# Kernel tuning notes

Hardware: AMD Instinct MI355X
Metric: run time of the kernel (lower is better)

Reference implementation:

```python
"""Hybrid autoregressive decoder trunk, DEPTH layers, pre-RMSNorm residual blocks.

Even layers: one combined input projection feeds two parallel head groups,
  HGRN2 gated linear recurrence with state expansion (4 heads) and
  RetNet multi-scale retention (4 heads). Both run in chunkwise-recurrent form.
  Their head outputs are concatenated into one output projection.
Odd layers: native sparse attention (NSA) with compressed-block, selected-block
  top-k (gathered) and sliding-window branches, each with its own K/V, mixed by
  sigmoid gates, ALiBi distance penalty on every branch.
Every layer: SwiGLU FFN. Final RMSNorm.

Input x: (BATCH, SEQ, D_MODEL) float32. Output: (BATCH, SEQ, D_MODEL).
"""
import jax, jax.numpy as jnp
from jax import lax
import numpy as np

D_MODEL = 1024
BATCH = 4
SEQ = 8192
DEPTH = 2

HGRN_HEADS = 4
HGRN_DK = D_MODEL // (2 * HGRN_HEADS)
HGRN_DV = D_MODEL // (2 * HGRN_HEADS)
RET_HEADS = 4
RET_DK = D_MODEL // (2 * RET_HEADS)
RET_DV = D_MODEL // (2 * RET_HEADS)
LIN_CHUNK = 64
EVEN_COLS = [HGRN_HEADS * HGRN_DK, HGRN_HEADS * HGRN_DK, HGRN_HEADS * HGRN_DV, HGRN_HEADS * HGRN_DV,
             RET_HEADS * RET_DK, RET_HEADS * RET_DK, RET_HEADS * RET_DV, RET_HEADS * RET_DV]
EVEN_MIX_OUT = HGRN_HEADS * HGRN_DV + RET_HEADS * RET_DV

NSA_HD = 64
NSA_HEADS = D_MODEL // NSA_HD
NSA_KV_GROUPS = 2
CMP_BLOCK = 32
CMP_STRIDE = 16
SLC_BLOCK = 64
SLC_TOPN = 16
WINDOW = 512
Q_BLOCK = 128
KVW = NSA_KV_GROUPS * NSA_HD
ODD_COLS = [NSA_HEADS * NSA_HD, KVW, KVW, KVW, KVW, KVW, KVW, 3 * NSA_HEADS]

FFN_HIDDEN = ((8 * D_MODEL // 3 + 255) // 256) * 256
N_EVEN = (DEPTH + 1) // 2
N_ODD = DEPTH // 2
RMS_EPS = 1e-6
NEG_INF = -1e30
FORCE_SCORE = 1e9


def rmsnorm(x, g):
    xf = x.astype(jnp.float32)
    y = xf * lax.rsqrt(jnp.mean(xf * xf, axis=-1, keepdims=True) + RMS_EPS)
    return (y * g.astype(jnp.float32)).astype(x.dtype)


def split_cols(a, sizes):
    return jnp.split(a, np.cumsum(sizes)[:-1].tolist(), axis=-1)


def to_chunks(a, c):
    b, t, h, d = a.shape
    return a.reshape(b, t // c, c, h, d).transpose(1, 0, 3, 2, 4)


def from_chunks(a):
    n, b, h, c, d = a.shape
    return a.transpose(1, 0, 3, 2, 4).reshape(b, n * c, h, d)


def hgrn2_chunked(q, k, v, log_f):
    """S_t = diag(f_t) S_{t-1} + k_t v_t^T, o_t = S_t^T q_t; q,k,log_f [B,T,H,dk], v [B,T,H,dv]."""
    b_, t_, h_, dk = q.shape
    dv = v.shape[-1]
    c = LIN_CHUNK
    causal = jnp.tril(jnp.ones((c, c), dtype=bool))[:, :, None]

    def step(state, inp):
        qi, ki, vi, gi = inp
        cum = jnp.cumsum(gi, axis=2)
        diff = cum[:, :, :, None, :] - cum[:, :, None, :, :]
        decay = jnp.exp(jnp.where(causal, diff, NEG_INF))
        attn = jnp.einsum('bhid,bhjd,bhijd->bhij', qi, ki, decay)
        out = jnp.einsum('bhij,bhjv->bhiv', attn, vi) + jnp.einsum('bhid,bhdv->bhiv', qi * jnp.exp(cum), state)
        last = cum[:, :, -1:, :]
        state = jnp.exp(last[:, :, 0, :])[..., None] * state + jnp.einsum('bhjd,bhjv->bhdv', ki * jnp.exp(last - cum), vi)
        return state, out

    s0 = jnp.zeros((b_, h_, dk, dv), jnp.float32)
    xs = tuple(to_chunks(a.astype(jnp.float32), c) for a in (q, k, v, log_f))
    _, o = lax.scan(step, s0, xs)
    return from_chunks(o)


def retention_chunked(q, k, v, log_gamma):
    """RetNet chunkwise retention with per-head scalar decay gamma_h; q,k [B,T,H,dk], v [B,T,H,dv]."""
    b_, t_, h_, dk = q.shape
    dv = v.shape[-1]
    c = LIN_CHUNK
    pos = jnp.arange(c, dtype=jnp.float32)
    rel = pos[:, None] - pos[None, :]
    decay = jnp.where(rel[None] >= 0, jnp.exp(jnp.maximum(rel, 0.0)[None] * log_gamma[:, None, None]), 0.0)
    q_decay = jnp.exp((pos + 1.0)[None, :] * log_gamma[:, None])[..., None]
    k_decay = jnp.exp((c - 1.0 - pos)[None, :] * log_gamma[:, None])[..., None]
    chunk_decay = jnp.exp(c * log_gamma)[:, None, None]

    def step(state, inp):
        qi, ki, vi = inp
        attn = jnp.einsum('bhid,bhjd->bhij', qi, ki) * decay
        out = jnp.einsum('bhij,bhjv->bhiv', attn, vi) + jnp.einsum('bhid,bhdv->bhiv', qi * q_decay, state)
        state = chunk_decay * state + jnp.einsum('bhjd,bhjv->bhdv', ki * k_decay, vi)
        return state, out

    s0 = jnp.zeros((b_, h_, dk, dv), jnp.float32)
    xs = tuple(to_chunks(a.astype(jnp.float32), c) for a in (q, k, v))
    _, o = lax.scan(step, s0, xs)
    return from_chunks(o)


def even_mixer(h, w_in, lower_bound, hgrn_norm, ret_norm, w_out):
    b_, t_, _ = h.shape
    hq, hf, hi, hg, rq, rk, rv, rg = split_cols(h @ w_in, EVEN_COLS)
    heads = lambda a, n: a.reshape(b_, t_, n, -1)
    f = lower_bound + (1.0 - lower_bound) * jax.nn.sigmoid(hf.astype(jnp.float32))
    o_h = hgrn2_chunked(heads(jax.nn.silu(hq), HGRN_HEADS), heads(1.0 - f, HGRN_HEADS),
                        heads(hi, HGRN_HEADS), heads(jnp.log(f), HGRN_HEADS))
    o_h = rmsnorm(o_h, hgrn_norm) * jax.nn.silu(heads(hg, HGRN_HEADS).astype(jnp.float32))
    log_gamma = jnp.log(1.0 - jnp.exp2(-5.0 - jnp.arange(RET_HEADS, dtype=jnp.float32)))
    o_r = retention_chunked(heads(rq, RET_HEADS), heads(rk, RET_HEADS) * (RET_DK ** -0.5),
                            heads(rv, RET_HEADS), log_gamma)
    o_r = rmsnorm(o_r, ret_norm) * jax.nn.silu(heads(rg, RET_HEADS).astype(jnp.float32))
    o = jnp.concatenate([o_h.reshape(b_, t_, -1), o_r.reshape(b_, t_, -1)], axis=-1)
    return o.astype(h.dtype) @ w_out


def alibi_slopes(n):
    return jnp.exp2(-8.0 * jnp.arange(1, n + 1, dtype=jnp.float32) / n)


def compress_blocks(k, pos_emb, w1, w2):
    """k [B,T,G,d] -> [B,NC,G,d]; block i covers positions [i*STRIDE, i*STRIDE + CMP_BLOCK)."""
    b_, t_, g_, d = k.shape
    r = CMP_BLOCK // CMP_STRIDE
    ch = k.reshape(b_, t_ // CMP_STRIDE, CMP_STRIDE, g_, d)
    nc = t_ // CMP_STRIDE - r + 1
    blocks = jnp.concatenate([ch[:, j:j + nc] for j in range(r)], axis=2)
    blocks = blocks + pos_emb[None, None, :, None, :]
    flat = blocks.transpose(0, 1, 3, 2, 4).reshape(b_, nc, g_, CMP_BLOCK * d)
    return jax.nn.silu(flat @ w1) @ w2


def cmp_to_slc_overlap(nc, ns):
    c0 = jnp.arange(nc) * CMP_STRIDE
    s0 = jnp.arange(ns) * SLC_BLOCK
    lo = jnp.maximum(c0[:, None], s0[None, :])
    hi = jnp.minimum(c0[:, None] + CMP_BLOCK, s0[None, :] + SLC_BLOCK)
    return (jnp.maximum(hi - lo, 0) / CMP_BLOCK).astype(jnp.float32)


def odd_mixer(h, w_in, cmp_pos_k, cmp_pos_v, cmp_w1_k, cmp_w2_k, cmp_w1_v, cmp_w2_v, w_out):
    b_, t_, _ = h.shape
    H, G, d = NSA_HEADS, NSA_KV_GROUPS, NSA_HD
    R = H // G
    q, kc, vc, ks, vs, kw, vw, gl = split_cols(h @ w_in, ODD_COLS)
    q = q.reshape(b_, t_, H, d) * (d ** -0.5)
    kvh = lambda a: a.reshape(b_, t_, G, d)
    k_cmp = compress_blocks(kvh(kc), cmp_pos_k, cmp_w1_k, cmp_w2_k)
    v_cmp = compress_blocks(kvh(vc), cmp_pos_v, cmp_w1_v, cmp_w2_v)
    nc = k_cmp.shape[1]
    ns = t_ // SLC_BLOCK
    n_sel = min(SLC_TOPN, ns)
    overlap = cmp_to_slc_overlap(nc, ns)
    c_end = jnp.arange(nc) * CMP_STRIDE + CMP_BLOCK - 1
    k_sb = kvh(ks).reshape(b_, ns, SLC_BLOCK, G, d).transpose(0, 3, 1, 2, 4)
    v_sb = kvh(vs).reshape(b_, ns, SLC_BLOCK, G, d).transpose(0, 3, 1, 2, 4)
    kw_pad = jnp.pad(kvh(kw), ((0, 0), (WINDOW, 0), (0, 0), (0, 0)))
    vw_pad = jnp.pad(kvh(vw), ((0, 0), (WINDOW, 0), (0, 0), (0, 0)))
    slopes = alibi_slopes(H).reshape(G, R)
    gates = jax.nn.sigmoid(gl.astype(jnp.float32)).reshape(b_, t_, H, 3)
    gather = jax.vmap(jax.vmap(lambda tbl, ix: tbl[ix]))
    nq = t_ // Q_BLOCK
    f32 = jnp.float32

    def block(args):
        n, qb, gb = args
        qg = qb.reshape(b_, Q_BLOCK, G, R, d)
        t = n * Q_BLOCK + jnp.arange(Q_BLOCK)
        s_c = jnp.einsum('bqgrd,bcgd->bgrqc', qg, k_cmp, preferred_element_type=f32)
        dist_c = (t[:, None] - c_end[None, :]).astype(f32)
        valid_c = dist_c >= 0
        s_c = jnp.where(valid_c, s_c - slopes[None, :, :, None, None] * dist_c, NEG_INF)
        p_c = jax.nn.softmax(s_c, axis=-1) * valid_c
        o_c = jnp.einsum('bgrqc,bcgd->bqgrd', p_c, v_cmp.astype(f32))
        p_slc = jnp.einsum('bgrqc,cj->bgqj', p_c, overlap)
        qblk = t // SLC_BLOCK
        js = jnp.arange(ns)
        forced = (js[None, :] == 0) | (js[None, :] == qblk[:, None]) | (js[None, :] == qblk[:, None] - 1)
        allowed = js[None, :] <= qblk[:, None]
        score = jnp.where(forced, FORCE_SCORE, jnp.where(allowed, p_slc, NEG_INF))
        _, idx = lax.top_k(score, n_sel)
        kg = gather(k_sb, idx)
        vg = gather(v_sb, idx)
        s_s = jnp.einsum('bqgrd,bgqnld->bgrqnl', qg, kg, preferred_element_type=f32)
        spos = idx[..., None] * SLC_BLOCK + jnp.arange(SLC_BLOCK)
        dist_s = (t[None, None, :, None, None] - spos).astype(f32)[:, :, None]
        s_s = jnp.where(dist_s >= 0, s_s - slopes[None, :, :, None, None, None] * dist_s, NEG_INF)
        p_s = jax.nn.softmax(s_s.reshape(b_, G, R, Q_BLOCK, -1), axis=-1).reshape(s_s.shape)
        o_s = jnp.einsum('bgrqnl,bgqnld->bqgrd', p_s, vg.astype(f32))
        kwb = lax.dynamic_slice_in_dim(kw_pad, n * Q_BLOCK, WINDOW + Q_BLOCK, axis=1)
        vwb = lax.dynamic_slice_in_dim(vw_pad, n * Q_BLOCK, WINDOW + Q_BLOCK, axis=1)
        wpos = n * Q_BLOCK - WINDOW + jnp.arange(WINDOW + Q_BLOCK)
        dist_w = t[:, None] - wpos[None, :]
        valid_w = (dist_w >= 0) & (dist_w < WINDOW) & (wpos[None, :] >= 0)
        s_w = jnp.einsum('bqgrd,bkgd->bgrqk', qg, kwb, preferred_element_type=f32)
        s_w = jnp.where(valid_w, s_w - slopes[None, :, :, None, None] * dist_w.astype(f32), NEG_INF)
        p_w = jax.nn.softmax(s_w, axis=-1)
        o_w = jnp.einsum('bgrqk,bkgd->bqgrd', p_w, vwb.astype(f32))
        g5 = gb.reshape(b_, Q_BLOCK, G, R, 3)
        o = g5[..., 0:1] * o_c + g5[..., 1:2] * o_s + g5[..., 2:3] * o_w
        return o.reshape(b_, Q_BLOCK, H * d)

    qblocks = q.reshape(b_, nq, Q_BLOCK, H, d).transpose(1, 0, 2, 3, 4)
    gblocks = gates.reshape(b_, nq, Q_BLOCK, H, 3).transpose(1, 0, 2, 3, 4)
    out = lax.map(block, (jnp.arange(nq), qblocks, gblocks))
    out = out.transpose(1, 0, 2, 3).reshape(b_, t_, H * d)
    return out.astype(h.dtype) @ w_out


def swiglu(h, w_gate_up, w_down):
    g, u = jnp.split(h @ w_gate_up, 2, axis=-1)
    return (jax.nn.silu(g) * u) @ w_down


def setup_inputs(seed: int = 0) -> dict:
    key = jax.random.key(seed)
    ks = jax.random.split(key, 20)
    f32 = jnp.float32
    w = lambda k, shape, fan_in: jax.random.normal(k, shape, f32) * (fan_in ** -0.5)
    gain = lambda k, shape: 1.0 + 0.02 * jax.random.normal(k, shape, f32)
    even_in = sum(EVEN_COLS)
    odd_in = sum(ODD_COLS)
    return {
        'x': jax.random.normal(ks[0], (BATCH, SEQ, D_MODEL), f32),
        'mix_norm': gain(ks[1], (DEPTH, D_MODEL)),
        'ffn_norm': gain(ks[2], (DEPTH, D_MODEL)),
        'final_norm': gain(ks[3], (D_MODEL,)),
        'even_w_in': w(ks[4], (N_EVEN, D_MODEL, even_in), D_MODEL),
        'hgrn_lower_bounds': 0.1 * jax.random.normal(ks[5], (N_EVEN + 1, HGRN_HEADS * HGRN_DK), f32),
        'hgrn_out_norm': gain(ks[6], (N_EVEN, HGRN_DV)),
        'ret_out_norm': gain(ks[7], (N_EVEN, RET_DV)),
        'even_w_out': w(ks[8], (N_EVEN, EVEN_MIX_OUT, D_MODEL), EVEN_MIX_OUT),
        'odd_w_in': w(ks[9], (N_ODD, D_MODEL, odd_in), D_MODEL),
        'cmp_pos_k': 0.1 * jax.random.normal(ks[10], (N_ODD, CMP_BLOCK, NSA_HD), f32),
        'cmp_pos_v': 0.1 * jax.random.normal(ks[11], (N_ODD, CMP_BLOCK, NSA_HD), f32),
        'cmp_w1_k': w(ks[12], (N_ODD, CMP_BLOCK * NSA_HD, NSA_HD), CMP_BLOCK * NSA_HD),
        'cmp_w2_k': w(ks[13], (N_ODD, NSA_HD, NSA_HD), NSA_HD),
        'cmp_w1_v': w(ks[14], (N_ODD, CMP_BLOCK * NSA_HD, NSA_HD), CMP_BLOCK * NSA_HD),
        'cmp_w2_v': w(ks[15], (N_ODD, NSA_HD, NSA_HD), NSA_HD),
        'odd_w_out': w(ks[16], (N_ODD, NSA_HEADS * NSA_HD, D_MODEL), NSA_HEADS * NSA_HD),
        'ffn_w_gate_up': w(ks[17], (DEPTH, D_MODEL, 2 * FFN_HIDDEN), D_MODEL),
        'ffn_w_down': w(ks[18], (DEPTH, FFN_HIDDEN, D_MODEL), FFN_HIDDEN),
    }


def reference(x, mix_norm, ffn_norm, final_norm, even_w_in, hgrn_lower_bounds, hgrn_out_norm,
              ret_out_norm, even_w_out, odd_w_in, cmp_pos_k, cmp_pos_v, cmp_w1_k, cmp_w2_k,
              cmp_w1_v, cmp_w2_v, odd_w_out, ffn_w_gate_up, ffn_w_down):
    lb_all = jnp.cumsum(jax.nn.softmax(hgrn_lower_bounds.astype(jnp.float32), axis=0), axis=0)
    h = x
    for layer in range(DEPTH):
        hn = rmsnorm(h, mix_norm[layer])
        if layer % 2 == 0:
            e = layer // 2
            h = h + even_mixer(hn, even_w_in[e], lb_all[e], hgrn_out_norm[e], ret_out_norm[e], even_w_out[e])
        else:
            o = layer // 2
            h = h + odd_mixer(hn, odd_w_in[o], cmp_pos_k[o], cmp_pos_v[o], cmp_w1_k[o], cmp_w2_k[o],
                              cmp_w1_v[o], cmp_w2_v[o], odd_w_out[o])
        h = h + swiglu(rmsnorm(h, ffn_norm[layer]), ffn_w_gate_up[layer], ffn_w_down[layer])
    return rmsnorm(h, final_norm)
```

## Files before the change

### kernel.hip

```cpp
#include <hip/hip_runtime.h>
#include <hip/hip_cooperative_groups.h>
#include <cstdio>
#include <cstdint>
namespace cg = cooperative_groups;
namespace pg8 {
#define PG8_LAS __attribute__((address_space(3)))
typedef unsigned short bf16_t;
typedef short bf16x8 __attribute__((ext_vector_type(8)));
typedef float f32x4 __attribute__((ext_vector_type(4)));
typedef unsigned u32x4 __attribute__((ext_vector_type(4)));
constexpr int BM = 256, BK = 64, HALF = 128, HTB = HALF * BK * 2  , STAGE_BYTES = 8 * HTB, NXCD = 8, WGM = 8;

__host__ __device__ __forceinline__ int lds_byte(int r, int c) { const int st = (r >> 4) * 2 + (c >> 5), rr = r & 15, cc = c & 31, ob = rr * 64 + cc * 2; return st * 1024 + (ob ^ (((ob >> 9) & 1) << 5)); }
__host__ __device__ __forceinline__ void stage_rc(int b, int& R, int& C) { const int st = b / 1024, sb = b % 1024, swz = sb ^ (((sb >> 9) & 1) << 5); R = (st >> 1) * 16 + swz / 64; C = (st & 1) * 32 + (swz % 64) / 2; }
__host__ __device__ __forceinline__ int perm32(int rho) { const int n = rho >> 4, i = rho & 15; return 8 * (i >> 2) + 4 * n + (i & 3); }

struct Unit { int pm, pn; };
struct Gemm { const bf16_t* A; const bf16_t* Bt; int M, N, K; };

struct StaticOrder {
    int nM, nN, nwg, G, c;
    __host__ __device__ void init(int M, int N, int G_, int c_) { nM = M / BM; nN = N / BM; nwg = nM * nN; G = G_; c = c_; }
    __host__ __device__ bool next(int i, Unit& u) const {
        const long L = (long)i * G + c; if (L >= nwg) return false;
        int wgid = (int)L; { const int q = nwg / NXCD, r = nwg % NXCD, xcd = wgid % NXCD, off = wgid / NXCD; wgid = (xcd < r ? xcd * (q + 1) : r * (q + 1) + (xcd - r) * q) + off; }
        const int nig = WGM * nN, gid = wgid / nig, fm = gid * WGM, gsz = (nM - fm) < WGM ? (nM - fm) : WGM;
        u.pm = fm + ((wgid % nig) % gsz); u.pn = (wgid % nig) / gsz; return true;
    }
    __device__ __forceinline__ void a_ready(const Unit&) const {}
    __device__ __forceinline__ void done(const Unit&) const {}
};

__device__ __forceinline__ unsigned cvt_pk_bf16(float lo, float hi) { unsigned r; asm volatile("v_cvt_pk_bf16_f32 %0, %1, %2" : "=v"(r) : "v"(lo), "v"(hi)); return r; }
template <class Epi, class Sched, bool ALIGN_EPI = false, bool SP2 = false>
__device__ __forceinline__ void gemm_phase(PG8_LAS unsigned char* lds, const Gemm g, const Sched& S, const Epi& E) {
    const int tid = threadIdx.x, wid = __builtin_amdgcn_readfirstlane(tid >> 6), lane = tid & 63, wr = wid >> 2, wc = wid & 3, fr = lane & 15, fq = lane >> 4;
    const int K = g.K, nt = K / BK;
    unsigned voffA[2], voffB[2];
#pragma unroll
    for (int i = 0; i < 2; ++i) { int R, C; stage_rc(tid * 16 + i * 8192, R, C); const int Rb = Epi::PERM ? ((R & ~31) + perm32(R & 31)) : R;
        voffA[i] = (unsigned)(R * K + C) * 2u; voffB[i] = (unsigned)(Rb * K + C) * 2u; }
    const size_t kstep = (size_t)(BK * 2);
    const size_t hstep = (size_t)HALF * K * 2;
    const size_t tstep = 2 * hstep;
    const unsigned ldsw = (unsigned)wid * 1024u;
    const int aoff = lds_byte(wr * 64 + fr, fq * 8), boff = lds_byte(wc * 32 + fr, fq * 8);
#define PG8_SA(b, h) (((b) * 2 + (h)) * HTB)
#define PG8_SB(b, h) ((4 + (b) * 2 + (h)) * HTB)
#define PG8_STAGE(bufoff, gbase, voff) do { _Pragma("unroll") for (int _i = 0; _i < 2; ++_i) \
        __builtin_amdgcn_global_load_lds((const unsigned*)((const char*)(gbase) + (voff)[_i]), (PG8_LAS unsigned*)(lds + (bufoff) + ldsw + _i * 8192), 16, 0, 0); } while (0)
#define PG8_LDA(dst, b, h) do { _Pragma("unroll") for (int m = 0; m < 4; ++m) _Pragma("unroll") for (int k = 0; k < 2; ++k) dst[m][k] = *(const PG8_LAS bf16x8*)(lds + PG8_SA(b, h) + aoff + m * 2048 + k * 1024); } while (0)
#define PG8_LDB(dst, b, h) do { _Pragma("unroll") for (int n = 0; n < 2; ++n) _Pragma("unroll") for (int k = 0; k < 2; ++k) dst[n][k] = *(const PG8_LAS bf16x8*)(lds + PG8_SB(b, h) + boff + n * 2048 + k * 1024); } while (0)
#define PG8_MMA(ai, bj, At, Bt) do { __builtin_amdgcn_s_setprio(1); _Pragma("unroll") for (int m = 0; m < 4; ++m) _Pragma("unroll") for (int n = 0; n < 2; ++n) _Pragma("unroll") for (int k = 0; k < 2; ++k) \
        acc[ai][bj][m][n] = __builtin_amdgcn_mfma_f32_16x16x32_bf16(Bt[n][k], At[m][k], acc[ai][bj][m][n], 0, 0, 0); __builtin_amdgcn_s_setprio(0); } while (0)
#define PG8_WAIT_V(n) asm volatile("s_waitcnt vmcnt(" #n ")" ::: "memory")
#define PG8_WAIT_L(n) asm volatile("s_waitcnt lgkmcnt(" #n ")" ::: "memory")
#define PG8_BAR __builtin_amdgcn_s_barrier()
#define PG8_SCHED __builtin_amdgcn_sched_barrier(0)
    Unit cur, nxt; int ui = 0;
    if (!S.next(0, cur)) return;
    f32x4 acc[2][2][4][2];
#pragma unroll
    for (int a = 0; a < 2; ++a)
#pragma unroll
        for (int b = 0; b < 2; ++b)
#pragma unroll
            for (int m = 0; m < 4; ++m)
#pragma unroll
                for (int n = 0; n < 2; ++n) acc[a][b][m][n] = (f32x4){0.f, 0.f, 0.f, 0.f};
    bf16x8 At[4][2], B0[2][2], B1[2][2];
    const char* cA = (const char*)g.A + (size_t)cur.pm * tstep; const char* cB = (const char*)g.Bt + (size_t)cur.pn * tstep;
    S.a_ready(cur);
    if constexpr (SP2) {
        PG8_STAGE(PG8_SB(0, 0), cB, voffB); PG8_STAGE(PG8_SB(0, 1), cB + hstep, voffB); PG8_STAGE(PG8_SA(0, 0), cA, voffA); PG8_STAGE(PG8_SA(0, 1), cA + hstep, voffA);
        if (wr == 1) PG8_BAR;
        PG8_WAIT_V(2); PG8_BAR;
        PG8_STAGE(PG8_SB(1, 0), cB + kstep, voffB); PG8_STAGE(PG8_SA(1, 0), cA + kstep, voffA); PG8_STAGE(PG8_SB(1, 1), cB + hstep + kstep, voffB);
        PG8_WAIT_V(6); PG8_BAR;
    } else {
        PG8_STAGE(PG8_SB(0, 0), cB, voffB); PG8_STAGE(PG8_SA(0, 0), cA, voffA); PG8_STAGE(PG8_SB(0, 1), cB + hstep, voffB); PG8_STAGE(PG8_SA(0, 1), cA + hstep, voffA);
        if (wr == 1) PG8_BAR;
        PG8_WAIT_V(4); PG8_BAR;
        PG8_STAGE(PG8_SB(1, 0), cB + kstep, voffB); PG8_STAGE(PG8_SA(1, 0), cA + kstep, voffA); PG8_STAGE(PG8_SB(1, 1), cB + hstep + kstep, voffB);
        PG8_WAIT_V(6); PG8_BAR;
    }
    for (;;) {
        const bool has_next = S.next(ui + 1, nxt);
        const char* nA = has_next ? (const char*)g.A + (size_t)nxt.pm * tstep : cA; const char* nB = has_next ? (const char*)g.Bt + (size_t)nxt.pn * tstep : cB;
        for (int t = 0; t < nt; t += 2) {
            const bool last = (t == nt - 2);
            const char* a1 = cA + (size_t)(t + 1) * kstep;
            const char* a2 = last ? nA : cA + (size_t)(t + 2) * kstep; const char* b2 = last ? nB : cB + (size_t)(t + 2) * kstep;
            const char* a3 = a2 + kstep; const char* b3 = b2 + kstep;
            if (last && has_next) S.a_ready(nxt);
            if constexpr (SP2) {
            PG8_LDB(B0, 0, 0); PG8_LDB(B1, 0, 1); PG8_SCHED; PG8_LDA(At, 0, 0); PG8_STAGE(PG8_SA(1, 1), a1 + hstep, voffA);
            PG8_WAIT_V(8); PG8_WAIT_L(0); PG8_BAR; PG8_MMA(0, 0, At, B0); PG8_MMA(0, 1, At, B1); PG8_BAR; PG8_SCHED;
            PG8_LDA(At, 0, 1); PG8_STAGE(PG8_SB(0, 0), b2, voffB); PG8_STAGE(PG8_SB(0, 1), b2 + hstep, voffB); PG8_STAGE(PG8_SA(0, 0), a2, voffA);
            PG8_WAIT_V(8); PG8_WAIT_L(0); PG8_BAR; PG8_MMA(1, 0, At, B0); PG8_MMA(1, 1, At, B1); PG8_BAR; PG8_SCHED;
            PG8_LDB(B0, 1, 0); PG8_LDB(B1, 1, 1); PG8_SCHED; PG8_LDA(At, 1, 0); PG8_STAGE(PG8_SA(0, 1), a2 + hstep, voffA);
            PG8_WAIT_V(8); PG8_WAIT_L(0); PG8_BAR; PG8_MMA(0, 0, At, B0); PG8_MMA(0, 1, At, B1); PG8_BAR; PG8_SCHED;
            PG8_LDA(At, 1, 1); PG8_STAGE(PG8_SB(1, 0), b3, voffB); PG8_STAGE(PG8_SB(1, 1), b3 + hstep, voffB); PG8_STAGE(PG8_SA(1, 0), a3, voffA);
            PG8_WAIT_V(8); PG8_WAIT_L(0); PG8_BAR; PG8_MMA(1, 0, At, B0); PG8_MMA(1, 1, At, B1); PG8_BAR; PG8_SCHED;
            } else {
            PG8_LDB(B0, 0, 0); PG8_SCHED; PG8_LDA(At, 0, 0); PG8_STAGE(PG8_SA(1, 1), a1 + hstep, voffA);
            PG8_WAIT_L(8); PG8_BAR; PG8_WAIT_L(0); PG8_MMA(0, 0, At, B0); PG8_BAR; PG8_SCHED;
            PG8_LDB(B1, 0, 1); PG8_STAGE(PG8_SB(0, 0), b2, voffB);
            PG8_BAR; PG8_WAIT_L(0); PG8_MMA(0, 1, At, B1); PG8_BAR;
            PG8_LDA(At, 0, 1); PG8_STAGE(PG8_SA(0, 0), a2, voffA);
            PG8_BAR; PG8_WAIT_L(0); PG8_MMA(1, 0, At, B0); PG8_BAR; PG8_SCHED;
            PG8_STAGE(PG8_SB(0, 1), b2 + hstep, voffB);
            PG8_WAIT_V(6); PG8_BAR; PG8_MMA(1, 1, At, B1); PG8_BAR;
            PG8_LDB(B0, 1, 0); PG8_SCHED; PG8_LDA(At, 1, 0); PG8_STAGE(PG8_SA(0, 1), a2 + hstep, voffA);
            PG8_WAIT_L(8); PG8_BAR; PG8_WAIT_L(0); PG8_MMA(0, 0, At, B0); PG8_BAR; PG8_SCHED;
            PG8_LDB(B1, 1, 1); PG8_STAGE(PG8_SB(1, 0), b3, voffB);
            PG8_BAR; PG8_WAIT_L(0); PG8_MMA(0, 1, At, B1); PG8_BAR;
            PG8_LDA(At, 1, 1); PG8_STAGE(PG8_SA(1, 0), a3, voffA);
            PG8_BAR; PG8_WAIT_L(0); PG8_MMA(1, 0, At, B0); PG8_BAR; PG8_SCHED;
            PG8_STAGE(PG8_SB(1, 1), b3 + hstep, voffB);
            PG8_WAIT_V(6); PG8_BAR; PG8_MMA(1, 1, At, B1); PG8_BAR;
            }
        }
        if constexpr (ALIGN_EPI) { if (wr == 0) PG8_BAR; }
        if constexpr (!Epi::AFTER_DRAIN) { E(acc, cur, wr, wc, fr, fq); S.done(cur); }
        if (!has_next) break;
#pragma unroll
        for (int a = 0; a < 2; ++a)
#pragma unroll
            for (int b = 0; b < 2; ++b)
#pragma unroll
                for (int m = 0; m < 4; ++m)
#pragma unroll
                    for (int n = 0; n < 2; ++n) acc[a][b][m][n] = (f32x4){0.f, 0.f, 0.f, 0.f};
        cur = nxt; cA = nA; cB = nB; ++ui;
        if constexpr (ALIGN_EPI) { if (wr == 1) PG8_BAR; }
    }
    PG8_WAIT_V(0);
    if constexpr (!ALIGN_EPI) { if (wr == 0) PG8_BAR; }
    PG8_BAR;
    if constexpr (Epi::AFTER_DRAIN) { E.fused(acc, cur, wr, wc, fr, fq, lds, wid, lane); S.done(cur); }
#undef PG8_SA
#undef PG8_SB
#undef PG8_STAGE
#undef PG8_LDA
#undef PG8_LDB
#undef PG8_MMA
#undef PG8_WAIT_V
#undef PG8_WAIT_L
#undef PG8_BAR
#undef PG8_SCHED
}
}
#define GAS __attribute__((address_space(1)))
#define LAS __attribute__((address_space(3)))
#define DI __device__ __forceinline__
typedef unsigned short bf16;
typedef short bf16x8 __attribute__((ext_vector_type(8)));
typedef short s16x4 __attribute__((ext_vector_type(4)));
typedef float f32x4 __attribute__((ext_vector_type(4)));
typedef float f32x2 __attribute__((ext_vector_type(2)));
typedef unsigned u32x4 __attribute__((ext_vector_type(4)));
typedef unsigned u32x2 __attribute__((ext_vector_type(2)));
typedef __bf16 bf16x2_t __attribute__((ext_vector_type(2)));
#define MFMA16(a, b, c) __builtin_amdgcn_mfma_f32_16x16x32_bf16((a), (b), (c), 0, 0, 0)

constexpr int NB = 4, T = 8192, D = 1024, M = NB * T, FF = 2816;
constexpr int EIN = 4096, OIN = 1840, OINP = 2048;
constexpr float RMS_EPS = 1e-6f, LOG2E = 1.4426950408889634f;
constexpr size_t MiB = 1u << 20;
constexpr size_t WS_EIN = 0, WS_EOUT = 8 * MiB, WS_OIN = 10 * MiB, WS_OOUT = 14 * MiB, WS_GU = 16 * MiB, WS_DN = 38 * MiB;
constexpr size_t WS_W1K = 49 * MiB, WS_W1V = WS_W1K + 256 * 1024, WS_W2K = WS_W1V + 256 * 1024, WS_W2V = WS_W2K + 8192;
constexpr size_t WS_CTL = 56 * MiB, CTL_BYTES = 16384, WS_RS = 57 * MiB;
constexpr size_t WS_DEC = 52 * MiB, WS_KCMP = 54 * MiB, WS_VCMPT = WS_KCMP + 512 * 1024;
constexpr size_t WS_Y = 64 * MiB;
constexpr size_t WS_VST = 192 * MiB, WS_VWT = 200 * MiB, WS_HB = 240 * MiB;
constexpr size_t WS_HN = 320 * MiB, WS_ST = 384 * MiB, WS_END = 512 * MiB;
constexpr size_t GU_STRIDE = (size_t)2 * FF * D, DN_STRIDE = (size_t)D * FF;
constexpr int LDS_BYTES = 163840;

DI unsigned pk2(float lo, float hi) { f32x2 v = {lo, hi}; return __builtin_bit_cast(unsigned, __builtin_convertvector(v, bf16x2_t)); }
DI bf16 f2bf(float f) { return (bf16)(pk2(f, 0.f) & 0xffffu); }
DI float bf2f(bf16 x) { return __uint_as_float(((unsigned)x) << 16); }
DI float bflo(unsigned w) { return __uint_as_float(w << 16); }
DI float bfhi(unsigned w) { return __uint_as_float(w & 0xffff0000u); }
DI float wave_sum(float v) {
#pragma unroll
    for (int o = 1; o < 64; o <<= 1) v += __shfl_xor(v, o);
    return v;
}
DI float ex2(float x) { return __builtin_amdgcn_exp2f(x); }
DI float sigmoidf_(float x) { return __builtin_amdgcn_rcpf(1.0f + __expf(-x)); }
DI float siluf_(float x) { return x * __builtin_amdgcn_rcpf(1.0f + __expf(-x)); }

DI float rowscale(const float* rs, int row, int fq) {
    const f32x4 p = *(const f32x4*)(rs + (size_t)row * 16 + 4 * fq);
    float s = (p.x + p.y) + (p.z + p.w); s += __shfl_xor(s, 16); s += __shfl_xor(s, 32);
    return rsqrtf(s * (1.f / D) + RMS_EPS);
}
struct EpiStore {
    static constexpr bool PERM = true, AFTER_DRAIN = false;
    bf16* O; int ldc; const float* rs;
    DI void operator()(const pg8::f32x4 (&acc)[2][2][4][2], const pg8::Unit& u, int wr, int wc, int fr, int fq) const {
        const int row0 = u.pm * 256 + wr * 64 + fr, col0 = u.pn * 256 + wc * 32 + 8 * fq;
#pragma unroll
        for (int ai = 0; ai < 2; ++ai)
#pragma unroll
            for (int m = 0; m < 4; ++m) { const int row = row0 + ai * 128 + m * 16; bf16* rowp = O + (size_t)row * ldc + col0;
                const float r = rs ? rowscale(rs, row, fq) : 1.f;
#pragma unroll
                for (int bj = 0; bj < 2; ++bj) { const pg8::f32x4 v0 = acc[ai][bj][m][0] * r, v1 = acc[ai][bj][m][1] * r;
                    u32x4 w; w.x = pk2(v0[0], v0[1]); w.y = pk2(v0[2], v0[3]); w.z = pk2(v1[0], v1[1]); w.w = pk2(v1[2], v1[3]);
                    *(u32x4*)(rowp + bj * 128) = w; } }
    }
};
struct EpiStoreLA {
    static constexpr bool PERM = true, AFTER_DRAIN = false;
    bf16* O;
    DI void operator()(const pg8::f32x4 (&acc)[2][2][4][2], const pg8::Unit& u, int wr, int wc, int fr, int fq) const {
        const int row0 = u.pm * 256 + wr * 64 + fr, col0 = u.pn * 256 + wc * 32 + 8 * fq;
#pragma unroll
        for (int ai = 0; ai < 2; ++ai)
#pragma unroll
            for (int m = 0; m < 4; ++m) { const int row = row0 + ai * 128 + m * 16; const int bb = row >> 13, n = (row >> 6) & 127, r = row & 63;
#pragma unroll
                for (int bj = 0; bj < 2; ++bj) { const int col = col0 + bj * 128; const int arr = (col >> 9) & 3, hh = ((col >> 11) << 2) | ((col >> 7) & 3), c = col & 127;
                    const pg8::f32x4 v0 = acc[ai][bj][m][0], v1 = acc[ai][bj][m][1];
                    u32x4 w; w.x = pk2(v0[0], v0[1]); w.y = pk2(v0[2], v0[3]); w.z = pk2(v1[0], v1[1]); w.w = pk2(v1[2], v1[3]);
                    *(u32x4*)(O + ((size_t)((((bb * 8 + hh) * 128 + n) * 4 + arr)) << 13) + r * 128 + c) = w; } }
    }
};
struct EpiSwiglu {
    static constexpr bool PERM = true, AFTER_DRAIN = false;
    bf16* O; const float* rs;
    DI void operator()(const pg8::f32x4 (&acc)[2][2][4][2], const pg8::Unit& u, int wr, int wc, int fr, int fq) const {
        const int row0 = u.pm * 256 + wr * 64 + fr, col0 = u.pn * 128 + wc * 32 + 8 * fq;
#pragma unroll
        for (int ai = 0; ai < 2; ++ai)
#pragma unroll
            for (int m = 0; m < 4; ++m) { const int row = row0 + ai * 128 + m * 16; bf16* rowp = O + (size_t)row * FF + col0;
                const float rsc = rowscale(rs, row, fq);
                float r[8];
#pragma unroll
                for (int n = 0; n < 2; ++n)
#pragma unroll
                    for (int e = 0; e < 4; ++e) { const float g = acc[ai][0][m][n][e] * rsc, up = acc[ai][1][m][n][e] * rsc; r[n * 4 + e] = g * __builtin_amdgcn_rcpf(1.0f + __expf(-g)) * up; }
                u32x4 w; w.x = pk2(r[0], r[1]); w.y = pk2(r[2], r[3]); w.z = pk2(r[4], r[5]); w.w = pk2(r[6], r[7]);
                *(u32x4*)rowp = w; }
    }
};
template <bool BASE_BF16, bool OUT_F32>
struct EpiResid {
    static constexpr bool PERM = false, AFTER_DRAIN = false;
    const float* basef; const bf16* baseh; float* out; bf16* hb; float* rs;
    DI void operator()(const pg8::f32x4 (&acc)[2][2][4][2], const pg8::Unit& u, int wr, int wc, int fr, int fq) const {
        const int row0 = u.pm * 256 + wr * 64 + fr, col0 = u.pn * 256 + wc * 32 + 4 * fq;
#pragma unroll
        for (int ai = 0; ai < 2; ++ai)
#pragma unroll
            for (int m = 0; m < 4; ++m) { const int row = row0 + ai * 128 + m * 16; const size_t off = (size_t)row * D + col0; float ss = 0.f;
#pragma unroll
                for (int bj = 0; bj < 2; ++bj)
#pragma unroll
                    for (int n = 0; n < 2; ++n) { const size_t o2 = off + bj * 128 + n * 16; const pg8::f32x4 a = acc[ai][bj][m][n];
                        f32x4 bs;
                        if (BASE_BF16) { const u32x2 bw = *(const u32x2*)(baseh + o2); bs = (f32x4){bflo(bw.x), bfhi(bw.x), bflo(bw.y), bfhi(bw.y)}; }
                        else bs = *(const f32x4*)(basef + o2);
                        f32x4 o; o.x = bs.x + a[0]; o.y = bs.y + a[1]; o.z = bs.z + a[2]; o.w = bs.w + a[3];
                        if (OUT_F32) *(f32x4*)(out + o2) = o;
                        else { u32x2 hw; hw.x = pk2(o.x, o.y); hw.y = pk2(o.z, o.w); *(u32x2*)(hb + o2) = hw; ss += (o.x * o.x + o.y * o.y) + (o.z * o.z + o.w * o.w); } }
                if (!OUT_F32) { ss += __shfl_xor(ss, 16); ss += __shfl_xor(ss, 32); if (fq == 0) rs[(size_t)row * 16 + u.pn * 4 + wc] = ss; } }
    }
};

DI void transpose_item(const float* W, int K, int N, int Npad, bf16* WT, int mode, LAS float* scr, int item, int lane, const float* gk = nullptr) {
    const int nblk = Npad / 32, kb = item / nblk, nb = item % nblk, k0 = 64 * kb, n0 = 32 * nb;
    const int nl = n0 + (lane & 31);
#pragma unroll 8
    for (int i = 0; i < 32; ++i) { const int kk = 2 * i + (lane >> 5); const float gv = gk ? gk[k0 + kk] : 1.f; scr[kk * 33 + (lane & 31)] = (nl < N) ? W[(size_t)(k0 + kk) * N + nl] * gv : 0.f; }
    asm volatile("s_waitcnt lgkmcnt(0)" ::: "memory");
    const int c = lane & 7;
    int drow0 = n0;
    if (mode == 1) { drow0 = (n0 < FF) ? (256 * (n0 >> 7) + (n0 & 127)) : (256 * ((n0 - FF) >> 7) + 128 + ((n0 - FF) & 127)); }
#pragma unroll
    for (int j = 0; j < 4; ++j) { const int n = (lane >> 3) + 8 * j; const LAS float* s = scr + (8 * c) * 33 + n;
        u32x4 o; o.x = pk2(s[0 * 33], s[1 * 33]); o.y = pk2(s[2 * 33], s[3 * 33]); o.z = pk2(s[4 * 33], s[5 * 33]); o.w = pk2(s[6 * 33], s[7 * 33]);
        *(u32x4*)(WT + (size_t)(drow0 + n) * K + k0 + 8 * c) = o; }
    asm volatile("s_waitcnt lgkmcnt(0)" ::: "memory");
}
DI void norm_rows_bf16(const float* h, const float* g, bf16* out, int gw, int ngw, int lane) {
    f32x4 gv[4];
#pragma unroll
    for (int j = 0; j < 4; ++j) gv[j] = *((const f32x4*)g + lane + 64 * j);
    for (int m0 = gw; m0 < M; m0 += 4 * ngw) {
        f32x4 v[4][4];
#pragma unroll
        for (int r = 0; r < 4; ++r) { const int m = m0 + r * ngw < M ? m0 + r * ngw : m0; const f32x4* xr = (const f32x4*)(h + (size_t)m * D) + lane;
#pragma unroll
            for (int j = 0; j < 4; ++j) v[r][j] = xr[64 * j]; }
#pragma unroll
        for (int r = 0; r < 4; ++r) { const int m = m0 + r * ngw; float s = 0.f;
#pragma unroll
            for (int j = 0; j < 4; ++j) s += (v[r][j].x * v[r][j].x + v[r][j].y * v[r][j].y) + (v[r][j].z * v[r][j].z + v[r][j].w * v[r][j].w);
            const float rr = rsqrtf(wave_sum(s) * (1.f / D) + RMS_EPS);
            if (m < M) { u32x2* o8 = (u32x2*)(out + (size_t)m * D) + lane;
#pragma unroll
                for (int j = 0; j < 4; ++j) { u32x2 w; w.x = pk2(v[r][j].x * rr * gv[j].x, v[r][j].y * rr * gv[j].y); w.y = pk2(v[r][j].z * rr * gv[j].z, v[r][j].w * rr * gv[j].w); o8[64 * j] = w; } } }
    }
}
DI void norm_final(const bf16* hb, const float* rs, const float* g, float* out, int gw, int ngw, int lane) {
    f32x4 gv[4];
#pragma unroll
    for (int j = 0; j < 4; ++j) gv[j] = *((const f32x4*)g + lane + 64 * j);
    for (int m0 = gw; m0 < M; m0 += 4 * ngw) {
        u32x2 v[4][4]; float pr[4];
#pragma unroll
        for (int r = 0; r < 4; ++r) { const int m = m0 + r * ngw < M ? m0 + r * ngw : m0; const u32x2* xr = (const u32x2*)(hb + (size_t)m * D) + lane;
#pragma unroll
            for (int j = 0; j < 4; ++j) v[r][j] = xr[64 * j];
            pr[r] = rs[(size_t)m * 16 + (lane & 15)]; }
#pragma unroll
        for (int r = 0; r < 4; ++r) { const int m = m0 + r * ngw; float s = pr[r];
            s += __shfl_xor(s, 1); s += __shfl_xor(s, 2); s += __shfl_xor(s, 4); s += __shfl_xor(s, 8);
            const float rr = rsqrtf(s * (1.f / D) + RMS_EPS);
            if (m < M) { f32x4* xo = (f32x4*)(out + (size_t)m * D) + lane;
#pragma unroll
                for (int j = 0; j < 4; ++j) { f32x4 o; o.x = bflo(v[r][j].x) * rr * gv[j].x; o.y = bfhi(v[r][j].x) * rr * gv[j].y; o.z = bflo(v[r][j].y) * rr * gv[j].z; o.w = bfhi(v[r][j].y) * rr * gv[j].w; xo[64 * j] = o; } } }
    }
}
typedef GAS unsigned gu32;
#define XB_TMO      128
#define XB_XCNT(j)  (256  + 64 * (j))
#define XB_XSUB(j)  (1280 + 64 * (j))
#define XB_XGEN(j)  (2304 + 64 * (j))
#define XB_TOP      3328
#define XB_TOPGEN   3392
#define XCD_BAR_WORDS 3456
#define XB_SPIN_CAP (1u << 18)

__device__ __forceinline__ unsigned xb_ld(unsigned* p)              { return __hip_atomic_load(p, __ATOMIC_RELAXED, __HIP_MEMORY_SCOPE_AGENT); }
__device__ __forceinline__ unsigned xb_add(unsigned* p, unsigned v) { return __hip_atomic_fetch_add(p, v, __ATOMIC_RELAXED, __HIP_MEMORY_SCOPE_AGENT); }
__device__ __forceinline__ unsigned xb_xcc_id() { return (unsigned)__builtin_amdgcn_s_getreg((3 << 11) | 20) & 0xFu; }
#define XB_SPIN(cond, bar) do { unsigned _sp = 0; while (cond) { __builtin_amdgcn_s_sleep(1); \
    if ((++_sp & 255u) == 0u) { if (xb_ld(&(bar)[XB_TMO])) break; if (_sp > XB_SPIN_CAP) { atomicAdd(&(bar)[XB_TMO], 1u); break; } } } } while (0)

struct XcdBarrier {
    unsigned* bar; unsigned x;
    volatile LAS unsigned* st;
};

__device__ __forceinline__ XcdBarrier xcd_barrier_post(unsigned* bar, volatile LAS unsigned* st) {
    XcdBarrier b; b.bar = bar; b.x = xb_xcc_id(); b.st = st;
    if (threadIdx.x == 0) (void)xb_add(&bar[XB_XCNT(b.x)], 1u);
    return b;
}
__device__ __forceinline__ void xcd_barrier_complete(unsigned* bar, unsigned x, unsigned& nloc, unsigned& nx) {
    const unsigned G = gridDim.x * gridDim.y * gridDim.z;
    unsigned sum, cnt, mine, sp = 0u;
    for (;;) {
        sum = 0u; cnt = 0u; mine = 0u;
#pragma unroll
        for (unsigned j = 0; j < 16; ++j) { const unsigned c = xb_ld(&bar[XB_XCNT(j)]); sum += c; cnt += (c > 0u) ? 1u : 0u; mine = (j == x) ? c : mine; }
        if (sum == G) break;
        __builtin_amdgcn_s_sleep(1);
        if ((++sp & 255u) == 0u) { if (xb_ld(&bar[XB_TMO])) break; if (sp > XB_SPIN_CAP) { atomicAdd(&bar[XB_TMO], 1u); break; } }
    }
    nloc = mine > 0u ? mine : 1u; nx = cnt > 0u ? cnt : 1u;
}

__device__ __forceinline__ void xcd_barrier(const XcdBarrier& b) {
    asm volatile("s_waitcnt vmcnt(0)" ::: "memory");
    __syncthreads();
    if (threadIdx.x == 0) {
        unsigned* bar = b.bar;
        __builtin_amdgcn_s_waitcnt(0);
        unsigned nloc = b.st[0], nx = b.st[1];
        if (nloc == 0u) { xcd_barrier_complete(bar, b.x, nloc, nx); b.st[0] = nloc; b.st[1] = nx; }
        const unsigned old = xb_add(&bar[XB_XSUB(b.x)], 1u);
        const unsigned gen = old / nloc;
        if (old + 1u == (gen + 1u) * nloc) {
            __builtin_amdgcn_fence(__ATOMIC_RELEASE, "agent");
            asm volatile("s_waitcnt vmcnt(0)" ::: "memory");
            const unsigned og = xb_add(&bar[XB_TOP], 1u);
            const unsigned tg = og / nx;
            if (og + 1u == (tg + 1u) * nx) xb_add(&bar[XB_TOPGEN], 1u);
            else XB_SPIN(xb_ld(&bar[XB_TOPGEN]) == tg, bar);
            __builtin_amdgcn_fence(__ATOMIC_ACQUIRE, "agent");
            xb_add(&bar[XB_XGEN(b.x)], 1u);
            asm volatile("s_waitcnt vmcnt(0)" ::: "memory");
        } else {
            XB_SPIN(xb_ld(&bar[XB_XGEN(b.x)]) == gen, bar);
            __builtin_amdgcn_fence(__ATOMIC_ACQUIRE, "agent");
            asm volatile("s_waitcnt vmcnt(0)" ::: "memory");
        }
    }
    __syncthreads();
}
constexpr int LA_UNITS = NB * 8 * 128;
constexpr int KT_LD = 72, QT_LD = 136;
#define LA_BAR() do { asm volatile("s_waitcnt lgkmcnt(0)" ::: "memory"); __builtin_amdgcn_s_barrier(); asm volatile("" ::: "memory"); } while (0)
struct LaRaw { unsigned f[16], qv[16], v[16]; float lba, lbb; };
DI void la_read_col(const LAS bf16* tile, int d, int rg, unsigned (&out)[16]) {
#pragma unroll
    for (int e = 0; e < 16; ++e) out[e] = tile[(16 * rg + e) * QT_LD + d];
}
template <bool WANT_Q>
DI void la_math(const LaRaw& R, int hh, float (&fd)[16], float (&kk)[16], float (&qq)[16]) {
    if (hh < 4) {
        const float mx = fmaxf(R.lba, R.lbb), ea = __expf(R.lba - mx), eb = __expf(R.lbb - mx), lbv = ea / (ea + eb);
#pragma unroll
        for (int e = 0; e < 16; ++e) { const float x = bf2f((bf16)R.f[e]); const float f = lbv + (1.f - lbv) * sigmoidf_(x); fd[e] = f; kk[e] = 1.f - f;
            if (WANT_Q) qq[e] = siluf_(bf2f((bf16)R.qv[e])); }
    } else {
        const int r = hh - 4; const float gam = 1.f - exp2f(-5.f - (float)r);
#pragma unroll
        for (int e = 0; e < 16; ++e) { fd[e] = gam; kk[e] = bf2f((bf16)R.f[e]) * 0.08838834764831845f; if (WANT_Q) qq[e] = bf2f((bf16)R.qv[e]); }
    }
}
DI void la_store_vt(const LaRaw& R, int d, int rg, LAS bf16* VT) {
    LAS u32x4* dst = (LAS u32x4*)(VT + d * KT_LD + 16 * rg);
    dst[0] = (u32x4){R.v[0] | (R.v[1] << 16), R.v[2] | (R.v[3] << 16), R.v[4] | (R.v[5] << 16), R.v[6] | (R.v[7] << 16)};
    dst[1] = (u32x4){R.v[8] | (R.v[9] << 16), R.v[10] | (R.v[11] << 16), R.v[12] | (R.v[13] << 16), R.v[14] | (R.v[15] << 16)};
}
#define LA_CH_LDS(base, ch) ((LAS u32x4*)((base) + ((ch) >> 4) * QT_LD + ((ch) & 15) * 8))
DI void la_state_phase(const bf16* Y0, const float* lbraw, bf16* ST, float* DEC, LAS unsigned char* lds) {
    LAS bf16* KT = (LAS bf16*)lds; LAS bf16* VT = KT + 128 * KT_LD; LAS float* tot = (LAS float*)(VT + 128 * KT_LD);
    LAS bf16* RF = KT; LAS bf16* RV = VT;
    const int tid = threadIdx.x, lane = tid & 63, w = tid >> 6, l15 = lane & 15, q = lane >> 4, d = tid & 127, rg = tid >> 7;
    u32x4 rf[2], rv[2]; float lba, lbb;
#define A1_FETCH(un) { const bf16* yb_ = Y0 + ((size_t)(un) << 15); const int li_ = ((((un) >> 7) & 3) << 7) + d; \
        _Pragma("unroll") for (int c_ = 0; c_ < 2; ++c_) { rf[c_] = *(const u32x4*)(yb_ + 8192 + (size_t)(tid + 512 * c_) * 8); rv[c_] = *(const u32x4*)(yb_ + 16384 + (size_t)(tid + 512 * c_) * 8); } \
        lba = lbraw[li_]; lbb = lbraw[512 + li_]; asm volatile("" ::: "memory"); }
#define A1_STORE() { _Pragma("unroll") for (int c_ = 0; c_ < 2; ++c_) { *LA_CH_LDS(RF, tid + 512 * c_) = rf[c_]; *LA_CH_LDS(RV, tid + 512 * c_) = rv[c_]; } }
    A1_FETCH(blockIdx.x)
    A1_STORE()
    LaRaw R; R.lba = lba; R.lbb = lbb;
    LA_BAR();
    for (int unit = blockIdx.x; unit < LA_UNITS; unit += gridDim.x) {
        const int hh = (unit >> 7) & 7;
        { const int nx = unit + (int)gridDim.x, un = nx < LA_UNITS ? nx : unit; A1_FETCH(un) }
        la_read_col(RF, d, rg, R.f); la_read_col(RV, d, rg, R.v);
        LA_BAR();
        float fd[16], kk[16], qq[16];
        la_math<false>(R, hh, fd, kk, qq);
        float run = 1.f;
#pragma unroll
        for (int e = 15; e >= 0; --e) { kk[e] *= run; run *= fd[e]; }
        tot[rg * 128 + d] = run;
        la_store_vt(R, d, rg, VT);
        LA_BAR();
        float post = 1.f, last = 1.f;
#pragma unroll
        for (int g2 = 0; g2 < 4; ++g2) { const float tv = tot[g2 * 128 + d]; if (g2 > rg) post *= tv; last *= tv; }
        unsigned wv[8];
#pragma unroll
        for (int e = 0; e < 8; ++e) wv[e] = pk2(kk[2 * e] * post, kk[2 * e + 1] * post);
        LAS u32x4* dst = (LAS u32x4*)(KT + d * KT_LD + 16 * rg);
        dst[0] = (u32x4){wv[0], wv[1], wv[2], wv[3]}; dst[1] = (u32x4){wv[4], wv[5], wv[6], wv[7]};
        if (rg == 0) DEC[(size_t)unit * 128 + d] = last;
        LA_BAR();
        f32x4 acc[8];
#pragma unroll
        for (int dt = 0; dt < 8; ++dt) acc[dt] = (f32x4){0.f, 0.f, 0.f, 0.f};
#pragma unroll
        for (int ks = 0; ks < 2; ++ks) { const bf16x8 bv = *(const LAS bf16x8*)(VT + (16 * w + l15) * KT_LD + 32 * ks + 8 * q);
#pragma unroll
            for (int dt = 0; dt < 8; ++dt) { const bf16x8 ak = *(const LAS bf16x8*)(KT + (16 * dt + l15) * KT_LD + 32 * ks + 8 * q); acc[dt] = MFMA16(ak, bv, acc[dt]); } }
        bf16* so = ST + (size_t)unit * 16384 + (16 * w + l15) * 128 + 4 * q;
#pragma unroll
        for (int dt = 0; dt < 8; ++dt) { u32x2 o; o.x = pk2(acc[dt][0], acc[dt][1]); o.y = pk2(acc[dt][2], acc[dt][3]); *(u32x2*)(so + 16 * dt) = o; }
        LA_BAR();
        A1_STORE()
        R.lba = lba; R.lbb = lbb;
        LA_BAR();
    }
#undef A1_FETCH
#undef A1_STORE
}
DI void la_scan_phase(bf16* ST, const float* DEC) {
    const int gid = blockIdx.x * 512 + threadIdx.x, nth = gridDim.x * 512;
    for (int wk = gid; wk < 32 * 4096; wk += nth) {
        const int bh = wk >> 12, e4 = (wk & 4095) * 4, d = e4 & 127;
        f32x4 s = {0.f, 0.f, 0.f, 0.f};
        bf16* sp = ST + (size_t)bh * 128 * 16384 + e4; const float* dp = DEC + (size_t)bh * 128 * 128 + d;
        for (int n0 = 0; n0 < 128; n0 += 8) {
            u32x2 uv[8]; f32x4 dv[8];
#pragma unroll
            for (int i = 0; i < 8; ++i) { uv[i] = *(const u32x2*)(sp + (size_t)(n0 + i) * 16384); dv[i] = *(const f32x4*)(dp + (size_t)(n0 + i) * 128); }
#pragma unroll
            for (int i = 0; i < 8; ++i) { u32x2 o; o.x = pk2(s.x, s.y); o.y = pk2(s.z, s.w); *(u32x2*)(sp + (size_t)(n0 + i) * 16384) = o;
                s.x = dv[i].x * s.x + bflo(uv[i].x); s.y = dv[i].y * s.y + bfhi(uv[i].x); s.z = dv[i].z * s.z + bflo(uv[i].y); s.w = dv[i].w * s.w + bfhi(uv[i].y); }
        }
    }
}
DI void la_out_phase(const bf16* Y0, const float* lbraw, const bf16* ST, const float* gh, const float* gr, bf16* MIX, LAS unsigned char* lds) {
    LAS bf16* QT = (LAS bf16*)lds; LAS bf16* K2 = QT + 64 * QT_LD; LAS bf16* QS = K2 + 64 * QT_LD; LAS bf16* VT = QS + 64 * QT_LD;
    LAS float* tot = (LAS float*)(VT + 128 * KT_LD); LAS float* ssq = tot + 512; LAS float* gnl = ssq + 128;
    LAS bf16* SB = (LAS bf16*)(gnl + 256);
    LAS bf16* GB = SB + 128 * QT_LD;
    LAS bf16* RQ = QT; LAS bf16* RF = K2; LAS bf16* RV = QS;
    const int tid = threadIdx.x, lane = tid & 63, w = tid >> 6, l15 = lane & 15, q = lane >> 4, d = tid & 127, rg = tid >> 7;
    const int it = w & 3, vh = w >> 2;
    const int irow = 16 * it + l15;
    if (tid < 256) gnl[tid] = tid < 128 ? gh[tid] : gr[tid - 128];
    u32x4 rr[6], s2[4], g2r[2]; float lba, lbb;
#define A3_FETCH(un) { const bf16* yb_ = Y0 + ((size_t)(un) << 15); const bf16* sp_ = ST + ((size_t)(un) << 14); const int li_ = ((((un) >> 7) & 3) << 7) + d; \
        _Pragma("unroll") for (int c_ = 0; c_ < 2; ++c_) { rr[c_] = *(const u32x4*)(yb_ + (size_t)(tid + 512 * c_) * 8); rr[2 + c_] = *(const u32x4*)(yb_ + 8192 + (size_t)(tid + 512 * c_) * 8); \
            rr[4 + c_] = *(const u32x4*)(yb_ + 16384 + (size_t)(tid + 512 * c_) * 8); g2r[c_] = *(const u32x4*)(yb_ + 24576 + (size_t)(tid + 512 * c_) * 8); } \
        _Pragma("unroll") for (int c_ = 0; c_ < 4; ++c_) s2[c_] = *(const u32x4*)(sp_ + (size_t)(tid + 512 * c_) * 8); \
        lba = lbraw[li_]; lbb = lbraw[512 + li_]; asm volatile("" ::: "memory"); }
#define A3_STORE() { _Pragma("unroll") for (int c_ = 0; c_ < 2; ++c_) { const int ch_ = tid + 512 * c_; *LA_CH_LDS(RQ, ch_) = rr[c_]; *LA_CH_LDS(RF, ch_) = rr[2 + c_]; *LA_CH_LDS(RV, ch_) = rr[4 + c_]; *LA_CH_LDS(GB, ch_) = g2r[c_]; } \
        _Pragma("unroll") for (int c_ = 0; c_ < 4; ++c_) *LA_CH_LDS(SB, tid + 512 * c_) = s2[c_]; }
    A3_FETCH(blockIdx.x)
    A3_STORE()
    LaRaw R; R.lba = lba; R.lbb = lbb;
    LA_BAR();
    for (int unit = blockIdx.x; unit < LA_UNITS; unit += gridDim.x) {
        const int b = unit >> 10, hh = (unit >> 7) & 7, n = unit & 127;
        const int row0 = b * T + n * 64;
        { const int nx = unit + (int)gridDim.x, un = nx < LA_UNITS ? nx : unit; A3_FETCH(un) }
        la_read_col(RQ, d, rg, R.qv); la_read_col(RF, d, rg, R.f); la_read_col(RV, d, rg, R.v);
        LA_BAR();
        float fd[16], kk[16], qq[16];
        la_math<true>(R, hh, fd, kk, qq);
        float run = 1.f;
#pragma unroll
        for (int e = 0; e < 16; ++e) { run *= fd[e]; fd[e] = run; }
        tot[rg * 128 + d] = run;
        la_store_vt(R, d, rg, VT);
        LA_BAR();
        float pre = 1.f;
#pragma unroll
        for (int g2 = 0; g2 < 4; ++g2) { const float tv = tot[g2 * 128 + d]; if (g2 < rg) pre *= tv; }
        const float ref = tot[d] * tot[128 + d], iref = __builtin_amdgcn_rcpf(ref);
#pragma unroll
        for (int e = 0; e < 16; ++e) { const float P = pre * fd[e], qP = qq[e] * P; const int j = 16 * rg + e;
            QT[j * QT_LD + d] = f2bf(qP * iref); K2[j * QT_LD + d] = f2bf(kk[e] * ref * __builtin_amdgcn_rcpf(P)); QS[j * QT_LD + d] = f2bf(qP); }
        LA_BAR();
        f32x4 at[4];
#pragma unroll
        for (int jt = 0; jt < 4; ++jt) at[jt] = (f32x4){0.f, 0.f, 0.f, 0.f};
#pragma unroll
        for (int ks = 0; ks < 4; ++ks) { const bf16x8 bq = *(const LAS bf16x8*)(QT + (16 * it + l15) * QT_LD + 32 * ks + 8 * q);
#pragma unroll
            for (int jt = 0; jt < 4; ++jt) { const bf16x8 ak = *(const LAS bf16x8*)(K2 + (16 * jt + l15) * QT_LD + 32 * ks + 8 * q); at[jt] = MFMA16(ak, bq, at[jt]); } }
#pragma unroll
        for (int jt = 0; jt < 4; ++jt)
#pragma unroll
            for (int r = 0; r < 4; ++r) { const int j = 16 * jt + 4 * q + r; if (j > irow) at[jt][r] = 0.f; }
        f32x4 o[4];
#pragma unroll
        for (int vt = 0; vt < 4; ++vt) o[vt] = (f32x4){0.f, 0.f, 0.f, 0.f};
#pragma unroll
        for (int k2 = 0; k2 < 2; ++k2) {
            u32x4 pw; pw.x = pk2(at[2 * k2][0], at[2 * k2][1]); pw.y = pk2(at[2 * k2][2], at[2 * k2][3]); pw.z = pk2(at[2 * k2 + 1][0], at[2 * k2 + 1][1]); pw.w = pk2(at[2 * k2 + 1][2], at[2 * k2 + 1][3]);
            const bf16x8 pf = __builtin_bit_cast(bf16x8, pw);
#pragma unroll
            for (int vt = 0; vt < 4; ++vt) { const LAS bf16* vp = VT + (64 * vh + 16 * vt + l15) * KT_LD + 32 * k2 + 4 * q;
                const u32x2 lo = *(const LAS u32x2*)vp, hi = *(const LAS u32x2*)(vp + 16);
                const bf16x8 av = __builtin_bit_cast(bf16x8, ((u32x4){lo.x, lo.y, hi.x, hi.y})); o[vt] = MFMA16(av, pf, o[vt]); }
        }
#pragma unroll
        for (int ks = 0; ks < 4; ++ks) { const bf16x8 bq = *(const LAS bf16x8*)(QS + (16 * it + l15) * QT_LD + 32 * ks + 8 * q);
#pragma unroll
            for (int vt = 0; vt < 4; ++vt) { const bf16x8 as = *(const LAS bf16x8*)(SB + (64 * vh + 16 * vt + l15) * QT_LD + 32 * ks + 8 * q); o[vt] = MFMA16(as, bq, o[vt]); } }
        float ss = 0.f;
#pragma unroll
        for (int vt = 0; vt < 4; ++vt) ss += (o[vt][0] * o[vt][0] + o[vt][1] * o[vt][1]) + (o[vt][2] * o[vt][2] + o[vt][3] * o[vt][3]);
        ss += __shfl_xor(ss, 16); ss += __shfl_xor(ss, 32);
        if (q == 0) ssq[vh * 64 + irow] = ss;
        LA_BAR();
        const float rs = rsqrtf((ssq[irow] + ssq[64 + irow]) * (1.f / 128.f) + RMS_EPS);
        const LAS float* gn = gnl + (hh < 4 ? 0 : 128);
        bf16* op = MIX + (size_t)(row0 + irow) * D + hh * 128;
#pragma unroll
        for (int vt = 0; vt < 4; ++vt) { const int v0 = 64 * vh + 16 * vt + 4 * q; const f32x4 gv = *(const LAS f32x4*)(gn + v0); const u32x2 gw = *(const LAS u32x2*)(GB + irow * QT_LD + v0);
            u32x2 ow; ow.x = pk2(o[vt][0] * rs * gv.x * siluf_(bflo(gw.x)), o[vt][1] * rs * gv.y * siluf_(bfhi(gw.x)));
            ow.y = pk2(o[vt][2] * rs * gv.z * siluf_(bflo(gw.y)), o[vt][3] * rs * gv.w * siluf_(bfhi(gw.y))); *(u32x2*)(op + v0) = ow; }
        LA_BAR();
        A3_STORE()
        R.lba = lba; R.lbb = lbb;
        LA_BAR();
    }
#undef A3_FETCH
#undef A3_STORE
}
constexpr int NC = 511, NCP = 512;
DI void nsa_compress_phase(const bf16* Y1, const float* posk, const float* posv, const bf16* w1kT, const bf16* w1vT, const bf16* w2kT, const bf16* w2vT,
                           bf16* KCMP, bf16* VCMPT, LAS unsigned char* lds, int gw, int ngw, int lane) {
    const int l15 = lane & 15, q = lane >> 4, wv = (threadIdx.x >> 6), grp = wv >> 2, nt = wv & 3;
    LAS bf16* h1s = (LAS bf16*)lds + grp * 16 * 72;
    for (int base = 0; base < 512; base += ngw / 4) {
        int task = base + (gw >> 2); const bool tvalid = task < 512; if (!tvalid) task = 511;
        const int kv = task & 1, rt = task >> 1;
        int r = rt * 16 + l15; const bool rvalid = tvalid && (r < NB * NC * 2); if (r >= NB * NC * 2) r = NB * NC * 2 - 1;
        const int b = r / (NC * 2), rem = r % (NC * 2), i = rem >> 1, g = rem & 1;
        const bf16* src = Y1 + (size_t)(b * T + 16 * i) * OINP + (kv ? 1152 : 1024) + g * 64;
        const float* pos = kv ? posv : posk; const bf16* w1 = (kv ? w1vT : w1kT) + (size_t)(16 * nt + l15) * 2048; const bf16* w2 = kv ? w2vT : w2kT;
        f32x4 acc = {0.f, 0.f, 0.f, 0.f};
#pragma unroll 8
        for (int ks = 0; ks < 64; ++ks) {
            const int p = ks >> 1, d0 = (ks & 1) * 32 + 8 * q;
            const u32x4 xv = *(const u32x4*)(src + (size_t)p * OINP + d0);
            const f32x4 p0 = *(const f32x4*)(pos + p * 64 + d0), p1 = *(const f32x4*)(pos + p * 64 + d0 + 4);
            u32x4 bw; bw.x = pk2(bflo(xv.x) + p0.x, bfhi(xv.x) + p0.y); bw.y = pk2(bflo(xv.y) + p0.z, bfhi(xv.y) + p0.w);
            bw.z = pk2(bflo(xv.z) + p1.x, bfhi(xv.z) + p1.y); bw.w = pk2(bflo(xv.w) + p1.z, bfhi(xv.w) + p1.w);
            const bf16x8 af = *(const bf16x8*)(w1 + 32 * ks + 8 * q);
            acc = MFMA16(af, __builtin_bit_cast(bf16x8, bw), acc);
        }
        { u32x2 hw; hw.x = pk2(siluf_(acc[0]), siluf_(acc[1])); hw.y = pk2(siluf_(acc[2]), siluf_(acc[3])); *(LAS u32x2*)(h1s + l15 * 72 + 16 * nt + 4 * q) = hw; }
        __syncthreads();
        f32x4 o2 = {0.f, 0.f, 0.f, 0.f};
#pragma unroll
        for (int k2 = 0; k2 < 2; ++k2) { const bf16x8 bf = *(const LAS bf16x8*)(h1s + l15 * 72 + 32 * k2 + 8 * q);
            const bf16x8 av = *(const bf16x8*)(w2 + (16 * nt + l15) * 64 + 32 * k2 + 8 * q); o2 = MFMA16(av, bf, o2); }
        if (rvalid) {
            if (kv == 0) { u32x2 ow; ow.x = pk2(o2[0], o2[1]); ow.y = pk2(o2[2], o2[3]); *(u32x2*)(KCMP + ((size_t)(b * 2 + g) * NCP + i) * 64 + 16 * nt + 4 * q) = ow; }
            else { bf16* op = VCMPT + (size_t)(b * 2 + g) * 64 * NCP + i;
#pragma unroll
                for (int r2 = 0; r2 < 4; ++r2) op[(size_t)(16 * nt + 4 * q + r2) * NCP] = f2bf(o2[r2]); }
        }
        __syncthreads();
    }
    for (int z = gw * 64 + lane; z < NB * 2 * 64; z += ngw * 64) { const int bg = z >> 6, dd = z & 63; KCMP[((size_t)bg * NCP + NC) * 64 + dd] = 0; VCMPT[((size_t)bg * 64 + dd) * NCP + NC] = 0; }
}
DI void nsa_vt_phase(const bf16* Y1, bf16* VST, bf16* VWT, int gw, int ngw, int lane) {
    for (int task = gw; task < 2 * NB * 2 * 128; task += ngw) {
        const int which = task & 1, g = (task >> 1) & 1, b = (task >> 2) & 3, blk = task >> 4;
        const int t = blk * 64 + lane;
        const bf16* src = Y1 + (size_t)(b * T + t) * OINP + (which ? 1664 : 1408) + g * 64;
        bf16* dst = (which ? VWT : VST) + (size_t)(b * 2 + g) * 64 * T + t;
        u32x4 v[8];
#pragma unroll
        for (int c = 0; c < 8; ++c) v[c] = *(const u32x4*)(src + 8 * c);
#pragma unroll
        for (int c = 0; c < 8; ++c) {
            dst[(size_t)(8 * c + 0) * T] = (bf16)(v[c].x & 0xffff); dst[(size_t)(8 * c + 1) * T] = (bf16)(v[c].x >> 16);
            dst[(size_t)(8 * c + 2) * T] = (bf16)(v[c].y & 0xffff); dst[(size_t)(8 * c + 3) * T] = (bf16)(v[c].y >> 16);
            dst[(size_t)(8 * c + 4) * T] = (bf16)(v[c].z & 0xffff); dst[(size_t)(8 * c + 5) * T] = (bf16)(v[c].z >> 16);
            dst[(size_t)(8 * c + 6) * T] = (bf16)(v[c].w & 0xffff); dst[(size_t)(8 * c + 7) * T] = (bf16)(v[c].w >> 16);
        }
    }
}
#define LDS_BAR() do { asm volatile("s_waitcnt lgkmcnt(0)" ::: "memory"); __builtin_amdgcn_s_barrier(); asm volatile("" ::: "memory"); } while (0)
constexpr int TL = 80;
constexpr int SLAB_LD = 132;
constexpr float C1 = 0.125f * LOG2E;
DI void tile_fetch(const bf16* kg, int ldk, const bf16* vg, int ldv, int tid, u32x4& kr, u32x4& vr) {
    const int r = tid >> 3, c = (tid & 7) * 8;
    kr = *(const u32x4*)(kg + (size_t)r * ldk + c); vr = *(const u32x4*)(vg + (size_t)r * ldv + c);
    asm volatile("" ::: "memory");
}
DI void tile_store(LAS bf16* Kb, LAS bf16* Vb, int tid, u32x4 kr, u32x4 vr) {
    const int r = tid >> 3, c = (tid & 7) * 8;
    *(LAS u32x4*)(Kb + r * TL + c) = kr;
    const int g32 = c & 32, k0 = c & 31, k1 = k0 + 4;
    const int p0 = 8 * ((k0 & 15) >> 2) + 4 * (k0 >> 4), p1 = 8 * ((k1 & 15) >> 2) + 4 * (k1 >> 4);
    *(LAS u32x2*)(Vb + r * TL + g32 + p0) = (u32x2){vr.x, vr.y}; *(LAS u32x2*)(Vb + r * TL + g32 + p1) = (u32x2){vr.z, vr.w};
}
DI void tile_scores(const LAS bf16* Kb, const bf16x8 (&qf)[2], int l15, int q, f32x4 (&sc)[4]) {
#pragma unroll
    for (int x = 0; x < 4; ++x) { sc[x] = (f32x4){0.f, 0.f, 0.f, 0.f};
#pragma unroll
        for (int ks = 0; ks < 2; ++ks) { const bf16x8 a = *(const LAS bf16x8*)(Kb + (16 * x + l15) * TL + 32 * ks + 8 * q); sc[x] = MFMA16(a, qf[ks], sc[x]); } }
}
DI void tile_pv(const LAS bf16* Vb, const float (&p)[16], f32x4 (&acc)[4], int l15, int q) {
#pragma unroll
    for (int k2 = 0; k2 < 2; ++k2) {
        u32x4 pw; pw.x = pk2(p[8 * k2], p[8 * k2 + 1]); pw.y = pk2(p[8 * k2 + 2], p[8 * k2 + 3]); pw.z = pk2(p[8 * k2 + 4], p[8 * k2 + 5]); pw.w = pk2(p[8 * k2 + 6], p[8 * k2 + 7]);
        const bf16x8 pf = __builtin_bit_cast(bf16x8, pw);
#pragma unroll
        for (int dt = 0; dt < 4; ++dt) { const bf16x8 av = *(const LAS bf16x8*)(Vb + (16 * dt + l15) * TL + 32 * k2 + 8 * q); acc[dt] = MFMA16(av, pf, acc[dt]); }
    }
}
template <bool MASKED, int KS>
DI float tile_probs(const f32x4 (&sc)[4], float (&p)[16], int d0, float slope2, unsigned lim, bool extra) {
    const float A = (MASKED || extra) ? -slope2 * (float)d0 : -INFINITY;
    const float r1 = slope2 * (float)KS, r2 = slope2 * (float)(2 * KS), r3 = slope2 * (float)(3 * KS);
    float psa = 0.f, psb = 0.f;
#pragma unroll
    for (int x = 0; x < 4; ++x) { const float bx = slope2 * (float)(16 * KS * x) + A;
        float v0 = sc[x][0] * C1 + bx, v1 = sc[x][1] * C1 + (bx + r1), v2 = sc[x][2] * C1 + (bx + r2), v3 = sc[x][3] * C1 + (bx + r3);
        asm("" : "+v"(v0)); asm("" : "+v"(v1)); asm("" : "+v"(v2)); asm("" : "+v"(v3));
        if (MASKED) { const int kb = 16 * KS * x;
            v0 = (extra && ((unsigned)(d0 - kb) < lim)) ? v0 : -INFINITY; v1 = (extra && ((unsigned)(d0 - kb - KS) < lim)) ? v1 : -INFINITY;
            v2 = (extra && ((unsigned)(d0 - kb - 2 * KS) < lim)) ? v2 : -INFINITY; v3 = (extra && ((unsigned)(d0 - kb - 3 * KS) < lim)) ? v3 : -INFINITY; }
        float p0 = ex2(v0), p1 = ex2(v1), p2 = ex2(v2), p3 = ex2(v3);
        asm("" : "+v"(p0)); asm("" : "+v"(p1)); asm("" : "+v"(p2)); asm("" : "+v"(p3));
        psa += p0; psb += p1; psa += p2; psb += p3;
        p[4 * x] = p0; p[4 * x + 1] = p1; p[4 * x + 2] = p2; p[4 * x + 3] = p3; }
    return psa + psb;
}
template <bool MASKED>
DI void tile_step(const LAS bf16* Kb, const LAS bf16* Vb, const bf16x8 (&qf)[2], f32x4 (&acc)[4], float& lp, int d0, float slope2, unsigned lim, bool extra, int l15, int q) {
    f32x4 sc[4]; tile_scores(Kb, qf, l15, q, sc);
    float p[16]; lp += tile_probs<MASKED, 1>(sc, p, d0, slope2, lim, extra);
    tile_pv(Vb, p, acc, l15, q);
}
DI void nsa_attn_phase(const bf16* Y1, const bf16* KCMP, const bf16* VCMPT, const bf16* VST, const bf16* VWT, bf16* MIX, LAS unsigned char* lds) {
    LAS bf16* KB0 = (LAS bf16*)lds;
    LAS bf16* VB0 = KB0 + 4 * 64 * TL;
    LAS float* slab = (LAS float*)(lds + 8 * 64 * TL * 2);
    LAS unsigned* selm = (LAS unsigned*)(slab + 8 * 16 * SLAB_LD);
    LAS unsigned* blist = selm + 64;
    LAS float* invl = (LAS float*)(blist + 132);
    const int tid = threadIdx.x, lane = tid & 63, w = tid >> 6, l15 = lane & 15, q = lane >> 4;
    LAS float* myslab = slab + w * 16 * SLAB_LD;
#define KSLOT(i) (KB0 + ((i) & 3) * 64 * TL)
#define VSLOT(i) (VB0 + ((i) & 3) * 64 * TL)
#define PAIR_PIPE(n, FETCH, COMP1, COMP2) { \
        FETCH(0, kr0, vr0) FETCH(1, kr1, vr1) tile_store(KSLOT(0), VSLOT(0), tid, kr0, vr0); tile_store(KSLOT(1), VSLOT(1), tid, kr1, vr1); \
        FETCH(2, kr0, vr0) FETCH(3, kr1, vr1) \
        LDS_BAR(); \
        int i_ = 0; \
        for (; i_ + 1 < (n); i_ += 2) { \
            COMP2(i_, i_ + 1) \
            tile_store(KSLOT(i_ + 2), VSLOT(i_ + 2), tid, kr0, vr0); tile_store(KSLOT(i_ + 3), VSLOT(i_ + 3), tid, kr1, vr1); \
            FETCH(i_ + 4, kr0, vr0) FETCH(i_ + 5, kr1, vr1) \
            LDS_BAR(); } \
        if (i_ < (n)) { COMP1(i_) LDS_BAR(); } }
    for (int u = blockIdx.x; u < NB * 2 * (T / 16); u += gridDim.x) {
        const int b = u & 3, g = (u >> 2) & 1;
        int tile = u >> 3;
        if ((int)gridDim.x == 256) { const int wq = (int)blockIdx.x >> 3, k = u >> 8; tile = k < 8 ? 8 * wq + k : 512 - 8 * (wq + 1) + (k - 8); }
        const int t0 = tile * 16, qblk = t0 >> 6;
        const int h = g * 8 + w; const float slope = exp2f(-0.5f * (float)(h + 1)), slope2 = slope * LOG2E;
        const int t = t0 + l15; const size_t row = (size_t)b * T + t;
        bf16x8 qf[2];
        qf[0] = *(const bf16x8*)(Y1 + row * OINP + h * 64 + 8 * q); qf[1] = *(const bf16x8*)(Y1 + row * OINP + h * 64 + 32 + 8 * q);
        const bf16* gl = Y1 + row * OINP + 1792 + h * 3;
        const float g0 = sigmoidf_(bf2f(gl[0])), g1 = sigmoidf_(bf2f(gl[1])), g2 = sigmoidf_(bf2f(gl[2]));
        f32x4 ot[4];
        u32x4 kr0, vr0, kr1, vr1;
        {
            const bf16* kc = KCMP + (size_t)(b * 2 + g) * NCP * 64; const bf16* vct = VCMPT + (size_t)(b * 2 + g) * 64 * NCP;
            const int nst = tile >= 1 ? ((tile - 1) >> 6) + 1 : 0;
            const int dc = t - 31 - 64 * q;
            float lp = 0.f, carry = 0.f;
            f32x4 acc[4];
#pragma unroll
            for (int dt = 0; dt < 4; ++dt) acc[dt] = (f32x4){0.f, 0.f, 0.f, 0.f};
            float inv = 0.f;
#define CMP_FETCH(idx, KR, VR) { const int i2_ = (idx) < nst ? (idx) : nst - 1; tile_fetch(kc + (size_t)(64 * i2_) * 64, 64, vct + 64 * i2_, NCP, tid, KR, VR); }
#define CMP_COMP1(s) { \
                f32x4 sc[4]; tile_scores(KSLOT(s), qf, l15, q, sc); \
                float sv[16]; \
                const int d0 = dc - 1024 * (s); \
                if (64 * (s) + 63 <= tile - 2) lp += tile_probs<false, 16>(sc, sv, d0, slope2, 0x7fffffffu, true); \
                else lp += tile_probs<true, 16>(sc, sv, d0, slope2, 0x7fffffffu, true); \
                _Pragma("unroll") for (int x = 0; x < 4; ++x) { const float hf_ = 0.5f * sv[4 * x + 3]; \
                    const float up_ = __shfl(hf_, (lane + 48) & 63);     \
                    myslab[l15 * SLAB_LD + 16 * (s) + 4 * x + q] = ((sv[4 * x] + sv[4 * x + 1]) + (sv[4 * x + 2] + hf_)) + (q > 0 ? up_ : carry); \
                    carry = up_; } \
                tile_pv(VSLOT(s), sv, acc, l15, q); }
#define CMP_COMP2(s, s2) { CMP_COMP1(s) CMP_COMP1(s2) }
            if (nst > 0) PAIR_PIPE(nst, CMP_FETCH, CMP_COMP1, CMP_COMP2)
#undef CMP_FETCH
#undef CMP_COMP1
#undef CMP_COMP2
            { float l = lp; l += __shfl_xor(l, 16); l += __shfl_xor(l, 32); inv = l > 0.f ? 1.0f / l : 0.f;
              if (q == 0) { invl[w * 16 + l15] = inv; myslab[l15 * SLAB_LD + 16 * nst] = carry; } }
            const float gi = g0 * inv;
#pragma unroll
            for (int dt = 0; dt < 4; ++dt) { ot[dt][0] = gi * acc[dt][0]; ot[dt][1] = gi * acc[dt][1]; ot[dt][2] = gi * acc[dt][2]; ot[dt][3] = gi * acc[dt][3]; }
        }
        LDS_BAR();
        unsigned u0 = 0, u1 = 0, u2 = 0, u3 = 0, am0 = 0, am1 = 0, am2 = 0, am3 = 0;
        {
            const int tokA = 2 * w, tokB = 2 * w + 1;
            float sA0 = 0.f, sA1 = 0.f, sB0 = 0.f, sB1 = 0.f;
#pragma unroll
            for (int ww = 0; ww < 8; ++ww) { const float ilA = invl[ww * 16 + tokA], ilB = invl[ww * 16 + tokB];
                sA0 += slab[(ww * 16 + tokA) * SLAB_LD + lane] * ilA; sA1 += slab[(ww * 16 + tokA) * SLAB_LD + lane + 64] * ilA;
                sB0 += slab[(ww * 16 + tokB) * SLAB_LD + lane] * ilB; sB1 += slab[(ww * 16 + tokB) * SLAB_LD + lane + 64] * ilB; }
            const int j0 = lane, j1 = lane + 64;
            const bool v0 = j0 <= qblk, v1 = j1 <= qblk;
            const bool f0 = (j0 == 0) || (j0 == qblk) || (j0 == qblk - 1), f1 = (j1 == qblk) || (j1 == qblk - 1);
            const unsigned kA0 = f0 ? 0x7f000000u : __float_as_uint(sA0), kA1 = f1 ? 0x7f000000u : __float_as_uint(sA1);
            const unsigned kB0 = f0 ? 0x7f000000u : __float_as_uint(sB0), kB1 = f1 ? 0x7f000000u : __float_as_uint(sB1);
            unsigned TA = 0u, TB = 0u;
#pragma unroll 1
            for (int bit = 30; bit >= 0; --bit) { const unsigned trA = TA | (1u << bit), trB = TB | (1u << bit);
                const int cA = __popcll(__ballot(v0 && kA0 >= trA)) + __popcll(__ballot(v1 && kA1 >= trA));
                const int cB = __popcll(__ballot(v0 && kB0 >= trB)) + __popcll(__ballot(v1 && kB1 >= trB));
                if (cA >= 16) TA = trA; if (cB >= 16) TB = trB; }
            const unsigned long long lt = (1ull << lane) - 1ull;
#define SEL_FINISH(tok, k0, k1, Tk) { \
                const bool gt0 = v0 && k0 > Tk, gt1 = v1 && k1 > Tk, eq0 = v0 && k0 == Tk, eq1 = v1 && k1 == Tk; \
                const unsigned long long mq0 = __ballot(eq0), mq1 = __ballot(eq1); \
                const int need = 16 - (__popcll(__ballot(gt0)) + __popcll(__ballot(gt1))); \
                const int r0 = __popcll(mq0 & lt), r1 = __popcll(mq0) + __popcll(mq1 & lt);        \
                const unsigned long long m0 = __ballot(gt0 || (eq0 && r0 < need)), m1 = __ballot(gt1 || (eq1 && r1 < need)); \
                if (lane == 0) { selm[(tok) * 4 + 0] = (unsigned)m0; selm[(tok) * 4 + 1] = (unsigned)(m0 >> 32); selm[(tok) * 4 + 2] = (unsigned)m1; selm[(tok) * 4 + 3] = (unsigned)(m1 >> 32); } }
            SEL_FINISH(tokA, kA0, kA1, TA)
            SEL_FINISH(tokB, kB0, kB1, TB)
#undef SEL_FINISH
        }
        LDS_BAR();
        {
            unsigned om = selm[lane], am = om;
            om |= __shfl_xor(om, 4); om |= __shfl_xor(om, 8); om |= __shfl_xor(om, 16); om |= __shfl_xor(om, 32);
            am &= __shfl_xor(am, 4); am &= __shfl_xor(am, 8); am &= __shfl_xor(am, 16); am &= __shfl_xor(am, 32);
            u0 = __builtin_amdgcn_readlane(om, 0); u1 = __builtin_amdgcn_readlane(om, 1); u2 = __builtin_amdgcn_readlane(om, 2); u3 = __builtin_amdgcn_readlane(om, 3);
            am0 = __builtin_amdgcn_readlane(am, 0); am1 = __builtin_amdgcn_readlane(am, 1); am2 = __builtin_amdgcn_readlane(am, 2); am3 = __builtin_amdgcn_readlane(am, 3);
            if (tid < 128) { const int wd = tid >> 5, bt = tid & 31;
                const unsigned uw = wd == 0 ? u0 : wd == 1 ? u1 : wd == 2 ? u2 : u3;
                if ((uw >> bt) & 1u) { const int pos = (wd > 0 ? __popc(u0) : 0) + (wd > 1 ? __popc(u1) : 0) + (wd > 2 ? __popc(u2) : 0) + __popc(uw & ((1u << bt) - 1u)); blist[pos] = (unsigned)tid; } }
        }
        const int nsel = __popc(u0) + __popc(u1) + __popc(u2) + __popc(u3);
        LDS_BAR();
        {
            const bf16* kb = Y1 + (size_t)b * T * OINP + 1280 + g * 64; const bf16* vt = VST + (size_t)(b * 2 + g) * 64 * T;
            float lp = 0.f; f32x4 acc[4];
#pragma unroll
            for (int dt = 0; dt < 4; ++dt) acc[dt] = (f32x4){0.f, 0.f, 0.f, 0.f};
#define SEL_FETCH(idx, KR, VR) { const int i2_ = (idx) < nsel ? (idx) : nsel - 1; const int j2_ = (int)__builtin_amdgcn_readfirstlane((int)blist[i2_]); tile_fetch(kb + (size_t)(64 * j2_) * OINP, OINP, vt + 64 * j2_, T, tid, KR, VR); }
#define SEL_PREP(i, j, selb, d0) \
                const int j = (int)__builtin_amdgcn_readfirstlane((int)blist[i]); \
                const int wd##j = j >> 5; const unsigned aw##j = wd##j == 0 ? am0 : wd##j == 1 ? am1 : wd##j == 2 ? am2 : am3; \
                const bool selb = (((aw##j >> (j & 31)) & 1u) != 0u) || (((selm[l15 * 4 + wd##j] >> (j & 31)) & 1u) != 0u); \
                const int d0 = t - 64 * j - 4 * q;
#define SEL_COMP1(i) { SEL_PREP(i, ja, sa_, da_) \
                if (ja < qblk) tile_step<false>(KSLOT(i), VSLOT(i), qf, acc, lp, da_, slope2, 0x7fffffffu, sa_, l15, q);        \
                else tile_step<true>(KSLOT(i), VSLOT(i), qf, acc, lp, da_, slope2, 0x7fffffffu, sa_, l15, q); }
#define SEL_COMP2(i, i2) { SEL_PREP(i, ja, sa_, da_) SEL_PREP(i2, jb, sb_, db_) \
                if (ja < qblk && jb < qblk) { tile_step<false>(KSLOT(i), VSLOT(i), qf, acc, lp, da_, slope2, 0x7fffffffu, sa_, l15, q); tile_step<false>(KSLOT(i2), VSLOT(i2), qf, acc, lp, db_, slope2, 0x7fffffffu, sb_, l15, q); } \
                else { tile_step<true>(KSLOT(i), VSLOT(i), qf, acc, lp, da_, slope2, 0x7fffffffu, sa_, l15, q); tile_step<true>(KSLOT(i2), VSLOT(i2), qf, acc, lp, db_, slope2, 0x7fffffffu, sb_, l15, q); } }
            PAIR_PIPE(nsel, SEL_FETCH, SEL_COMP1, SEL_COMP2)
#undef SEL_FETCH
#undef SEL_PREP
#undef SEL_COMP1
#undef SEL_COMP2
            float l = lp; l += __shfl_xor(l, 16); l += __shfl_xor(l, 32);
            const float sc = l > 0.f ? g1 / l : 0.f;
#pragma unroll
            for (int dt = 0; dt < 4; ++dt) { ot[dt][0] += sc * acc[dt][0]; ot[dt][1] += sc * acc[dt][1]; ot[dt][2] += sc * acc[dt][2]; ot[dt][3] += sc * acc[dt][3]; }
        }
        {
            const bf16* kb = Y1 + (size_t)b * T * OINP + 1536 + g * 64; const bf16* vt = VWT + (size_t)(b * 2 + g) * 64 * T;
            float lp = 0.f; f32x4 acc[4];
#pragma unroll
            for (int dt = 0; dt < 4; ++dt) acc[dt] = (f32x4){0.f, 0.f, 0.f, 0.f};
            int kstart = t0 - 511; kstart = kstart < 0 ? 0 : (kstart & ~63);
            const int nw = ((t0 + 15 - kstart) >> 6) + 1;
#define WIN_FETCH(idx, KR, VR) { const int i2_ = (idx) < nw ? (idx) : nw - 1; const int k2_ = kstart + 64 * i2_; tile_fetch(kb + (size_t)k2_ * OINP, OINP, vt + k2_, T, tid, KR, VR); }
#define WIN_INT(i) ((kstart + 64 * (i)) + 63 <= t0 && (kstart + 64 * (i)) >= t0 - 496)
#define WIN_COMP1(i) { const int d0_ = t - (kstart + 64 * (i)) - 4 * q; \
                if (WIN_INT(i)) tile_step<false>(KSLOT(i), VSLOT(i), qf, acc, lp, d0_, slope2, 512u, true, l15, q); \
                else tile_step<true>(KSLOT(i), VSLOT(i), qf, acc, lp, d0_, slope2, 512u, true, l15, q); }
#define WIN_COMP2(i, i2) { const int da_ = t - (kstart + 64 * (i)) - 4 * q, db_ = da_ - 64; \
                if (WIN_INT(i) && WIN_INT(i2)) { tile_step<false>(KSLOT(i), VSLOT(i), qf, acc, lp, da_, slope2, 512u, true, l15, q); tile_step<false>(KSLOT(i2), VSLOT(i2), qf, acc, lp, db_, slope2, 512u, true, l15, q); } \
                else { tile_step<true>(KSLOT(i), VSLOT(i), qf, acc, lp, da_, slope2, 512u, true, l15, q); tile_step<true>(KSLOT(i2), VSLOT(i2), qf, acc, lp, db_, slope2, 512u, true, l15, q); } }
            PAIR_PIPE(nw, WIN_FETCH, WIN_COMP1, WIN_COMP2)
#undef WIN_FETCH
#undef WIN_INT
#undef WIN_COMP1
#undef WIN_COMP2
            float l = lp; l += __shfl_xor(l, 16); l += __shfl_xor(l, 32);
            const float sc = l > 0.f ? g2 / l : 0.f;
#pragma unroll
            for (int dt = 0; dt < 4; ++dt) { ot[dt][0] += sc * acc[dt][0]; ot[dt][1] += sc * acc[dt][1]; ot[dt][2] += sc * acc[dt][2]; ot[dt][3] += sc * acc[dt][3]; }
        }
        bf16* op = MIX + row * D + h * 64 + 4 * q;
#pragma unroll
        for (int dt = 0; dt < 4; ++dt) { u32x2 ow; ow.x = pk2(ot[dt][0], ot[dt][1]); ow.y = pk2(ot[dt][2], ot[dt][3]); *(u32x2*)(op + 16 * dt) = ow; }
    }
#undef KSLOT
#undef VSLOT
#undef PAIR_PIPE
}
struct Args { const float* in[19]; float* out; unsigned char* ws; int ph_lo, ph_hi; };
constexpr int N_PHASES = 18;
template <class Epi>
DI void run_gemm(LAS unsigned char* lds, const bf16* A, const bf16* Bt, int N, int K, const Epi& E) {
    pg8::Gemm g{A, Bt, M, N, K}; pg8::StaticOrder S; S.init(M, N, (int)gridDim.x, (int)blockIdx.x);
    pg8::gemm_phase<Epi, pg8::StaticOrder, true, true>(lds, g, S, E);
}
__global__ void __launch_bounds__(512, 2) mega(Args a) {
    extern __shared__ __attribute__((aligned(16))) unsigned char lds_raw[];
    LAS unsigned char* lds = (LAS unsigned char*)lds_raw;
    cg::grid_group grid = cg::this_grid();
    volatile LAS unsigned* bst = (volatile LAS unsigned*)(lds + LDS_BYTES - 64);
    if (threadIdx.x < 2) bst[threadIdx.x] = 0u;
    __syncthreads();
    XcdBarrier xbar = xcd_barrier_post((unsigned*)(a.ws + WS_CTL), bst);
    const int tid = threadIdx.x, lane = tid & 63, wave = __builtin_amdgcn_readfirstlane(tid >> 6);
    const int gw = blockIdx.x * 8 + wave, ngw = gridDim.x * 8;
#define WSP(off) ((bf16*)(a.ws + (off)))
#define W_EIN WSP(WS_EIN)
#define W_EOUT WSP(WS_EOUT)
#define W_OIN WSP(WS_OIN)
#define W_OOUT WSP(WS_OOUT)
#define W_GU WSP(WS_GU)
#define W_DN WSP(WS_DN)
#define W1K WSP(WS_W1K)
#define W1V WSP(WS_W1V)
#define W2K WSP(WS_W2K)
#define W2V WSP(WS_W2V)
#define DEC ((float*)(a.ws + WS_DEC))
#define KCMP WSP(WS_KCMP)
#define VCMPT WSP(WS_VCMPT)
#define Y WSP(WS_Y)
#define VST WSP(WS_VST)
#define VWT WSP(WS_VWT)
#define HN WSP(WS_HN)
#define ST WSP(WS_ST)
#define RS ((float*)(a.ws + WS_RS))
#define HB WSP(WS_HB)
    const int lo = a.ph_lo, hi = a.ph_hi;
#define PH(k) if (lo <= (k) && (k) < hi)
#define SEAM(k) if (lo <= (k) && (k) + 1 < hi && hi > 0) { if (a.ph_lo < 0) grid.sync();   xcd_barrier(xbar); }
    PH(0) {
        LAS float* scr = (LAS float*)(lds + wave * 8448);
        constexpr int I0 = 2048, I1 = 512, I2 = 1024, I3 = 512, I4 = 2816, I5 = 1408, I6 = 64, I7 = 2;
        constexpr int NIT = I0 + I1 + I2 + I3 + 2 * I4 + 2 * I5 + 2 * I6 + 2 * I7;
        for (int it = gw; it < NIT; it += ngw) {
            int r = it;
            if (r < I0) { transpose_item(a.in[4], 1024, EIN, EIN, W_EIN, 0, scr, r, lane); continue; } r -= I0;
            if (r < I1) { transpose_item(a.in[8], 1024, 1024, 1024, W_EOUT, 0, scr, r, lane); continue; } r -= I1;
            if (r < I2) { transpose_item(a.in[9], 1024, OIN, OINP, W_OIN, 0, scr, r, lane, a.in[1] + D); continue; } r -= I2;
            if (r < I3) { transpose_item(a.in[16], 1024, 1024, 1024, W_OOUT, 0, scr, r, lane); continue; } r -= I3;
            if (r < 2 * I4) { const int l = r / I4; transpose_item(a.in[17] + (size_t)l * D * 2 * FF, 1024, 2 * FF, 2 * FF, W_GU + (size_t)l * GU_STRIDE, 1, scr, r % I4, lane, a.in[2] + l * D); continue; } r -= 2 * I4;
            if (r < 2 * I5) { const int l = r / I5; transpose_item(a.in[18] + (size_t)l * FF * D, FF, 1024, 1024, W_DN + (size_t)l * DN_STRIDE, 0, scr, r % I5, lane); continue; } r -= 2 * I5;
            if (r < I6) { transpose_item(a.in[12], 2048, 64, 64, W1K, 0, scr, r, lane); continue; } r -= I6;
            if (r < I6) { transpose_item(a.in[14], 2048, 64, 64, W1V, 0, scr, r, lane); continue; } r -= I6;
            if (r < I7) { transpose_item(a.in[13], 64, 64, 64, W2K, 0, scr, r, lane); continue; } r -= I7;
            transpose_item(a.in[15], 64, 64, 64, W2V, 0, scr, r, lane);
        }
        norm_rows_bf16(a.in[0], a.in[1], HN, gw, ngw, lane);
    }
    SEAM(0);
    PH(1) { EpiStoreLA E{Y}; run_gemm(lds, HN, W_EIN, EIN, 1024, E); }
    SEAM(1);
    PH(2) { la_state_phase(Y, a.in[5], ST, DEC, lds); }
    SEAM(2);
    PH(3) { la_scan_phase(ST, DEC); }
    SEAM(3);
    PH(4) { la_out_phase(Y, a.in[5], ST, a.in[6], a.in[7], HN, lds); }
    SEAM(4);
    PH(5) { EpiResid<false, false> E{a.in[0], nullptr, nullptr, HB, RS}; run_gemm(lds, HN, W_EOUT, 1024, 1024, E); }
    SEAM(5);
    PH(7) { EpiSwiglu E{Y, RS}; run_gemm(lds, HB, W_GU, 2 * FF, 1024, E); }
    SEAM(7);
    PH(8) { EpiResid<true, false> E{nullptr, HB, nullptr, HB, RS + 16 * M}; run_gemm(lds, Y, W_DN, 1024, FF, E); }
    SEAM(8);
    PH(10) { EpiStore E{Y, OINP, RS + 16 * M}; run_gemm(lds, HB, W_OIN, OINP, 1024, E); }
    SEAM(10);
    PH(11) { nsa_compress_phase(Y, a.in[10], a.in[11], W1K, W1V, W2K, W2V, KCMP, VCMPT, lds, gw, ngw, lane); nsa_vt_phase(Y, VST, VWT, gw, ngw, lane); }
    SEAM(11);
    PH(12) { nsa_attn_phase(Y, KCMP, VCMPT, VST, VWT, HN, lds); }
    SEAM(12);
    PH(13) { EpiResid<true, false> E{nullptr, HB, nullptr, HB, RS + 32 * M}; run_gemm(lds, HN, W_OOUT, 1024, 1024, E); }
    SEAM(13);
    PH(15) { EpiSwiglu E{Y, RS + 32 * M}; run_gemm(lds, HB, W_GU + GU_STRIDE, 2 * FF, 1024, E); }
    SEAM(15);
    PH(16) { EpiResid<true, false> E{nullptr, HB, nullptr, HB, RS}; run_gemm(lds, Y, W_DN + DN_STRIDE, 1024, FF, E); }
    SEAM(16);
    PH(17) { norm_final(HB, RS, a.in[3], a.out, gw, ngw, lane); }
#undef PH
#undef SEAM
}

extern "C" void kernel_launch(void* const* d_in, const int* in_sizes, int n_in, void* d_out, int out_size, void* d_ws, size_t ws_size, hipStream_t stream) {
    static int grid = 0;
    if (grid == 0) {
        if (n_in != 19 || in_sizes[0] != M * D || out_size != M * D || ws_size < WS_END) { fprintf(stderr, "kernel_launch: unexpected shapes (n_in %d, in0 %d, out %d, ws %zu)\n", n_in, n_in > 0 ? in_sizes[0] : -1, out_size, ws_size); grid = -1; return; }
        int dev = 0, cus = 0, per_cu = 0;
        (void)hipGetDevice(&dev); (void)hipDeviceGetAttribute(&cus, hipDeviceAttributeMultiprocessorCount, dev);
        if (hipFuncSetAttribute((const void*)mega, hipFuncAttributeMaxDynamicSharedMemorySize, LDS_BYTES) != hipSuccess) { fprintf(stderr, "kernel_launch: hipFuncSetAttribute failed\n"); grid = -1; return; }
        if (hipOccupancyMaxActiveBlocksPerMultiprocessor(&per_cu, (const void*)mega, 512, LDS_BYTES) != hipSuccess || per_cu < 1) { fprintf(stderr, "kernel_launch: occupancy query says %d\n", per_cu); per_cu = 1; }
        (void)hipGetLastError();
        grid = cus * 1;
    }
    if (grid < 0) return;
    if (hipMemsetAsync((char*)d_ws + WS_CTL, 0, CTL_BYTES, stream) != hipSuccess) { fprintf(stderr, "kernel_launch: memset failed\n"); return; }
    Args a{};
    for (int i = 0; i < 19; ++i) a.in[i] = (const float*)d_in[i];
    a.out = (float*)d_out; a.ws = (unsigned char*)d_ws; a.ph_lo = 0; a.ph_hi = N_PHASES;
    void* args[] = {&a};
    hipError_t e = hipLaunchCooperativeKernel((const void*)mega, dim3(grid), dim3(512), args, LDS_BYTES, stream);
    if (e != hipSuccess) fprintf(stderr, "kernel_launch: cooperative launch failed: %s (grid %d)\n", hipGetErrorString(e), grid);
#ifdef PROBE_PHASES
    { const int pp[] = {PROBE_PHASES};
      for (unsigned i = 0; i < sizeof(pp) / sizeof(pp[0]); ++i) { a.ph_lo = pp[i]; a.ph_hi = pp[i] + 1; (void)hipLaunchCooperativeKernel((const void*)mega, dim3(grid), dim3(512), args, LDS_BYTES, stream); } }
#endif
}
```

Before: 2.622 ms.

## Restructure linear-attention phases into range-based scan and tune epilogues and NSA pipeline

Adds a range-based chunked linear-attention path (per-workgroup state over 16 chunks, short cross-range scan, then output) used when the grid is 256 blocks. It also widens the residual-epilogue and norm stores to 16-byte vectors, folds the RMS scale into the SwiGLU exponent, vectorises the weight transpose loads, and computes the NSA row sums with an extra MFMA instead of shuffles. Further pieces are Q prefetch for the next NSA unit, a new tile order, padded LDS strides, skipping stores to padded columns, and dropping the grid.sync at most seams. The main aims are to cut sequential scan cost, sync overhead and memory-instruction count. In exchange it adds new code paths, and removing grid syncs relies on the XCD barriers alone being enough for correctness.

```diff
diff --git a/kernel.hip b/kernel.hip
--- a/kernel.hip
+++ b/kernel.hip
@@ -199,7 +199,7 @@
 }
 struct EpiStore {
     static constexpr bool PERM = true, AFTER_DRAIN = false;
-    bf16* O; int ldc; const float* rs;
+    bf16* O; int ldc; const float* rs; int nvalid;
     DI void operator()(const pg8::f32x4 (&acc)[2][2][4][2], const pg8::Unit& u, int wr, int wc, int fr, int fq) const {
         const int row0 = u.pm * 256 + wr * 64 + fr, col0 = u.pn * 256 + wc * 32 + 8 * fq;
 #pragma unroll
@@ -210,7 +210,7 @@
 #pragma unroll
                 for (int bj = 0; bj < 2; ++bj) { const pg8::f32x4 v0 = acc[ai][bj][m][0] * r, v1 = acc[ai][bj][m][1] * r;
                     u32x4 w; w.x = pk2(v0[0], v0[1]); w.y = pk2(v0[2], v0[3]); w.z = pk2(v1[0], v1[1]); w.w = pk2(v1[2], v1[3]);
-                    *(u32x4*)(rowp + bj * 128) = w; } }
+                    if (col0 + bj * 128 < nvalid) *(u32x4*)(rowp + bj * 128) = w; } }
     }
 };
 struct EpiStoreLA {
@@ -238,45 +238,49 @@
         for (int ai = 0; ai < 2; ++ai)
 #pragma unroll
             for (int m = 0; m < 4; ++m) { const int row = row0 + ai * 128 + m * 16; bf16* rowp = O + (size_t)row * FF + col0;
-                const float rsc = rowscale(rs, row, fq);
+                const float rsc = rowscale(rs, row, fq), c1 = -rsc * LOG2E, c2 = rsc * rsc;
                 float r[8];
 #pragma unroll
                 for (int n = 0; n < 2; ++n)
 #pragma unroll
-                    for (int e = 0; e < 4; ++e) { const float g = acc[ai][0][m][n][e] * rsc, up = acc[ai][1][m][n][e] * rsc; r[n * 4 + e] = g * __builtin_amdgcn_rcpf(1.0f + __expf(-g)) * up; }
+                    for (int e = 0; e < 4; ++e) { const float g = acc[ai][0][m][n][e], up = acc[ai][1][m][n][e];
+                        r[n * 4 + e] = (g * up) * (c2 * __builtin_amdgcn_rcpf(1.0f + __builtin_amdgcn_exp2f(g * c1))); }
                 u32x4 w; w.x = pk2(r[0], r[1]); w.y = pk2(r[2], r[3]); w.z = pk2(r[4], r[5]); w.w = pk2(r[6], r[7]);
                 *(u32x4*)rowp = w; }
     }
 };
 template <bool BASE_BF16, bool OUT_F32>
 struct EpiResid {
-    static constexpr bool PERM = false, AFTER_DRAIN = false;
+    static constexpr bool PERM = true, AFTER_DRAIN = false;
     const float* basef; const bf16* baseh; float* out; bf16* hb; float* rs;
     DI void operator()(const pg8::f32x4 (&acc)[2][2][4][2], const pg8::Unit& u, int wr, int wc, int fr, int fq) const {
-        const int row0 = u.pm * 256 + wr * 64 + fr, col0 = u.pn * 256 + wc * 32 + 4 * fq;
+        const int row0 = u.pm * 256 + wr * 64 + fr, col0 = u.pn * 256 + wc * 32 + 8 * fq;
 #pragma unroll
         for (int ai = 0; ai < 2; ++ai)
 #pragma unroll
             for (int m = 0; m < 4; ++m) { const int row = row0 + ai * 128 + m * 16; const size_t off = (size_t)row * D + col0; float ss = 0.f;
 #pragma unroll
-                for (int bj = 0; bj < 2; ++bj)
-#pragma unroll
-                    for (int n = 0; n < 2; ++n) { const size_t o2 = off + bj * 128 + n * 16; const pg8::f32x4 a = acc[ai][bj][m][n];
-                        f32x4 bs;
-                        if (BASE_BF16) { const u32x2 bw = *(const u32x2*)(baseh + o2); bs = (f32x4){bflo(bw.x), bfhi(bw.x), bflo(bw.y), bfhi(bw.y)}; }
-                        else bs = *(const f32x4*)(basef + o2);
-                        f32x4 o; o.x = bs.x + a[0]; o.y = bs.y + a[1]; o.z = bs.z + a[2]; o.w = bs.w + a[3];
-                        if (OUT_F32) *(f32x4*)(out + o2) = o;
-                        else { u32x2 hw; hw.x = pk2(o.x, o.y); hw.y = pk2(o.z, o.w); *(u32x2*)(hb + o2) = hw; ss += (o.x * o.x + o.y * o.y) + (o.z * o.z + o.w * o.w); } }
+                for (int bj = 0; bj < 2; ++bj) { const size_t o2 = off + bj * 128; const pg8::f32x4 a0 = acc[ai][bj][m][0], a1 = acc[ai][bj][m][1];
+                    f32x4 b0, b1;
+                    if (BASE_BF16) { const u32x4 bw = *(const u32x4*)(baseh + o2); b0 = (f32x4){bflo(bw.x), bfhi(bw.x), bflo(bw.y), bfhi(bw.y)}; b1 = (f32x4){bflo(bw.z), bfhi(bw.z), bflo(bw.w), bfhi(bw.w)}; }
+                    else { b0 = *(const f32x4*)(basef + o2); b1 = *(const f32x4*)(basef + o2 + 4); }
+                    f32x4 o0, o1; o0.x = b0.x + a0[0]; o0.y = b0.y + a0[1]; o0.z = b0.z + a0[2]; o0.w = b0.w + a0[3]; o1.x = b1.x + a1[0]; o1.y = b1.y + a1[1]; o1.z = b1.z + a1[2]; o1.w = b1.w + a1[3];
+                    if (OUT_F32) { *(f32x4*)(out + o2) = o0; *(f32x4*)(out + o2 + 4) = o1; }
+                    else { u32x4 hw; hw.x = pk2(o0.x, o0.y); hw.y = pk2(o0.z, o0.w); hw.z = pk2(o1.x, o1.y); hw.w = pk2(o1.z, o1.w); *(u32x4*)(hb + o2) = hw;
+                        ss += ((o0.x * o0.x + o0.y * o0.y) + (o0.z * o0.z + o0.w * o0.w)) + ((o1.x * o1.x + o1.y * o1.y) + (o1.z * o1.z + o1.w * o1.w)); } }
                 if (!OUT_F32) { ss += __shfl_xor(ss, 16); ss += __shfl_xor(ss, 32); if (fq == 0) rs[(size_t)row * 16 + u.pn * 4 + wc] = ss; } }
     }
 };
 
 DI void transpose_item(const float* W, int K, int N, int Npad, bf16* WT, int mode, LAS float* scr, int item, int lane, const float* gk = nullptr) {
     const int nblk = Npad / 32, kb = item / nblk, nb = item % nblk, k0 = 64 * kb, n0 = 32 * nb;
-    const int nl = n0 + (lane & 31);
-#pragma unroll 8
-    for (int i = 0; i < 32; ++i) { const int kk = 2 * i + (lane >> 5); const float gv = gk ? gk[k0 + kk] : 1.f; scr[kk * 33 + (lane & 31)] = (nl < N) ? W[(size_t)(k0 + kk) * N + nl] * gv : 0.f; }
+    const int n4 = (lane & 7) * 4, nl = n0 + n4;
+    f32x4 wv[8];
+#pragma unroll
+    for (int i = 0; i < 8; ++i) { const int kk = 8 * i + (lane >> 3); wv[i] = (nl < N) ? *(const f32x4*)(W + (size_t)(k0 + kk) * N + nl) : (f32x4){0.f, 0.f, 0.f, 0.f}; }
+#pragma unroll
+    for (int i = 0; i < 8; ++i) { const int kk = 8 * i + (lane >> 3); const float gv = gk ? gk[k0 + kk] : 1.f; LAS float* sp = scr + kk * 33 + n4;
+        sp[0] = wv[i].x * gv; sp[1] = wv[i].y * gv; sp[2] = wv[i].z * gv; sp[3] = wv[i].w * gv; }
     asm volatile("s_waitcnt lgkmcnt(0)" ::: "memory");
     const int c = lane & 7;
     int drow0 = n0;
@@ -290,21 +294,23 @@
 DI void norm_rows_bf16(const float* h, const float* g, bf16* out, int gw, int ngw, int lane) {
     f32x4 gv[4];
 #pragma unroll
-    for (int j = 0; j < 4; ++j) gv[j] = *((const f32x4*)g + lane + 64 * j);
+    for (int j = 0; j < 4; ++j) gv[j] = *((const f32x4*)g + 2 * lane + 128 * (j >> 1) + (j & 1));
     for (int m0 = gw; m0 < M; m0 += 4 * ngw) {
         f32x4 v[4][4];
 #pragma unroll
-        for (int r = 0; r < 4; ++r) { const int m = m0 + r * ngw < M ? m0 + r * ngw : m0; const f32x4* xr = (const f32x4*)(h + (size_t)m * D) + lane;
-#pragma unroll
-            for (int j = 0; j < 4; ++j) v[r][j] = xr[64 * j]; }
+        for (int r = 0; r < 4; ++r) { const int m = m0 + r * ngw < M ? m0 + r * ngw : m0; const f32x4* xr = (const f32x4*)(h + (size_t)m * D) + 2 * lane;
+#pragma unroll
+            for (int j = 0; j < 4; ++j) v[r][j] = xr[128 * (j >> 1) + (j & 1)]; }
 #pragma unroll
         for (int r = 0; r < 4; ++r) { const int m = m0 + r * ngw; float s = 0.f;
 #pragma unroll
             for (int j = 0; j < 4; ++j) s += (v[r][j].x * v[r][j].x + v[r][j].y * v[r][j].y) + (v[r][j].z * v[r][j].z + v[r][j].w * v[r][j].w);
             const float rr = rsqrtf(wave_sum(s) * (1.f / D) + RMS_EPS);
-            if (m < M) { u32x2* o8 = (u32x2*)(out + (size_t)m * D) + lane;
-#pragma unroll
-                for (int j = 0; j < 4; ++j) { u32x2 w; w.x = pk2(v[r][j].x * rr * gv[j].x, v[r][j].y * rr * gv[j].y); w.y = pk2(v[r][j].z * rr * gv[j].z, v[r][j].w * rr * gv[j].w); o8[64 * j] = w; } } }
+            if (m < M) { u32x4* o16 = (u32x4*)(out + (size_t)m * D) + lane;
+#pragma unroll
+                for (int jj = 0; jj < 2; ++jj) { const f32x4 a = v[r][2 * jj], c = v[r][2 * jj + 1]; const f32x4 ga = gv[2 * jj], gc = gv[2 * jj + 1]; u32x4 w;
+                    w.x = pk2(a.x * rr * ga.x, a.y * rr * ga.y); w.y = pk2(a.z * rr * ga.z, a.w * rr * ga.w); w.z = pk2(c.x * rr * gc.x, c.y * rr * gc.y); w.w = pk2(c.z * rr * gc.z, c.w * rr * gc.w);
+                    o16[64 * jj] = w; } } }
     }
 }
 DI void norm_final(const bf16* hb, const float* rs, const float* g, float* out, int gw, int ngw, int lane) {
@@ -396,7 +402,7 @@
     __syncthreads();
 }
 constexpr int LA_UNITS = NB * 8 * 128;
-constexpr int KT_LD = 72, QT_LD = 136;
+constexpr int KT_LD = 80, QT_LD = 144;
 #define LA_BAR() do { asm volatile("s_waitcnt lgkmcnt(0)" ::: "memory"); __builtin_amdgcn_s_barrier(); asm volatile("" ::: "memory"); } while (0)
 struct LaRaw { unsigned f[16], qv[16], v[16]; float lba, lbb; };
 DI void la_read_col(const LAS bf16* tile, int d, int rg, unsigned (&out)[16]) {
@@ -584,6 +590,187 @@
 #undef A3_FETCH
 #undef A3_STORE
 }
+
+DI void la_range_state(const bf16* Y0, const float* lbraw, float* SR, float* DT, LAS unsigned char* lds) {
+    LAS bf16* KT = (LAS bf16*)lds; LAS bf16* VT = KT + 128 * KT_LD; LAS float* tot = (LAS float*)(VT + 128 * KT_LD); LAS float* decl = tot + 512;
+    LAS bf16* RF = KT; LAS bf16* RV = VT;
+    const int tid = threadIdx.x, lane = tid & 63, w = tid >> 6, l15 = lane & 15, q = lane >> 4, d = tid & 127, rg = tid >> 7;
+    const int wgi = blockIdx.x, unit0 = (wgi >> 3) * 128 + (wgi & 7) * 16;
+    u32x4 rf[2], rv[2]; float lba, lbb;
+#define R1_FETCH(un) { const bf16* yb_ = Y0 + ((size_t)(un) << 15); const int li_ = ((((un) >> 7) & 3) << 7) + d; \
+        _Pragma("unroll") for (int c_ = 0; c_ < 2; ++c_) { rf[c_] = *(const u32x4*)(yb_ + 8192 + (size_t)(tid + 512 * c_) * 8); rv[c_] = *(const u32x4*)(yb_ + 16384 + (size_t)(tid + 512 * c_) * 8); } \
+        lba = lbraw[li_]; lbb = lbraw[512 + li_]; asm volatile("" ::: "memory"); }
+#define R1_STORE() { _Pragma("unroll") for (int c_ = 0; c_ < 2; ++c_) { *LA_CH_LDS(RF, tid + 512 * c_) = rf[c_]; *LA_CH_LDS(RV, tid + 512 * c_) = rv[c_]; } }
+    R1_FETCH(unit0)
+    R1_STORE()
+    LaRaw R; R.lba = lba; R.lbb = lbb;
+    f32x4 acc[8];
+#pragma unroll
+    for (int dt = 0; dt < 8; ++dt) acc[dt] = (f32x4){0.f, 0.f, 0.f, 0.f};
+    float dtot = 1.f;
+    LA_BAR();
+    for (int c = 0; c < 16; ++c) {
+        const int unit = unit0 + c, hh = (unit >> 7) & 7;
+        { const int un = c + 1 < 16 ? unit + 1 : unit; R1_FETCH(un) }
+        la_read_col(RF, d, rg, R.f); la_read_col(RV, d, rg, R.v);
+        LA_BAR();
+        float fd[16], kk[16], qq[16];
+        la_math<false>(R, hh, fd, kk, qq);
+        float run = 1.f;
+#pragma unroll
+        for (int e = 15; e >= 0; --e) { kk[e] *= run; run *= fd[e]; }
+        tot[rg * 128 + d] = run;
+        la_store_vt(R, d, rg, VT);
+        LA_BAR();
+        float post = 1.f, last = 1.f;
+#pragma unroll
+        for (int g2 = 0; g2 < 4; ++g2) { const float tv = tot[g2 * 128 + d]; if (g2 > rg) post *= tv; last *= tv; }
+        unsigned wv[8];
+#pragma unroll
+        for (int e = 0; e < 8; ++e) wv[e] = pk2(kk[2 * e] * post, kk[2 * e + 1] * post);
+        LAS u32x4* dst = (LAS u32x4*)(KT + d * KT_LD + 16 * rg);
+        dst[0] = (u32x4){wv[0], wv[1], wv[2], wv[3]}; dst[1] = (u32x4){wv[4], wv[5], wv[6], wv[7]};
+        if (rg == 0) { decl[d] = last; dtot *= last; }
+        LA_BAR();
+#pragma unroll
+        for (int dt = 0; dt < 8; ++dt) { const f32x4 dv = *(const LAS f32x4*)(decl + 16 * dt + 4 * q); acc[dt][0] *= dv.x; acc[dt][1] *= dv.y; acc[dt][2] *= dv.z; acc[dt][3] *= dv.w; }
+#pragma unroll
+        for (int ks = 0; ks < 2; ++ks) { const bf16x8 bv = *(const LAS bf16x8*)(VT + (16 * w + l15) * KT_LD + 32 * ks + 8 * q);
+#pragma unroll
+            for (int dt = 0; dt < 8; ++dt) { const bf16x8 ak = *(const LAS bf16x8*)(KT + (16 * dt + l15) * KT_LD + 32 * ks + 8 * q); acc[dt] = MFMA16(ak, bv, acc[dt]); } }
+        LA_BAR();
+        R1_STORE()
+        R.lba = lba; R.lbb = lbb;
+        LA_BAR();
+    }
+    float* so = SR + (size_t)wgi * 16384 + (16 * w + l15) * 128 + 4 * q;
+#pragma unroll
+    for (int dt = 0; dt < 8; ++dt) *(f32x4*)(so + 16 * dt) = acc[dt];
+    if (rg == 0) DT[(size_t)wgi * 128 + d] = dtot;
+#undef R1_FETCH
+#undef R1_STORE
+}
+DI void la_range_scan(float* SR, const float* DT) {
+    const int gid = blockIdx.x * 512 + threadIdx.x;
+    const int bh = gid >> 12, e4 = (gid & 4095) * 4, d = e4 & 127;
+    f32x4 s = {0.f, 0.f, 0.f, 0.f};
+    float* sp = SR + (size_t)bh * 8 * 16384 + e4; const float* dp = DT + (size_t)bh * 8 * 128 + d;
+    f32x4 uv[8], dv[8];
+#pragma unroll
+    for (int i = 0; i < 8; ++i) { uv[i] = *(const f32x4*)(sp + (size_t)i * 16384); dv[i] = *(const f32x4*)(dp + (size_t)i * 128); }
+#pragma unroll
+    for (int i = 0; i < 8; ++i) { *(f32x4*)(sp + (size_t)i * 16384) = s; s = dv[i] * s + uv[i]; }
+}
+DI void la_range_out(const bf16* Y0, const float* lbraw, const float* SR, const float* gh, const float* gr, bf16* MIX, LAS unsigned char* lds) {
+    LAS bf16* QT = (LAS bf16*)lds; LAS bf16* K2 = QT + 64 * QT_LD; LAS bf16* QS = K2 + 64 * QT_LD; LAS bf16* VT = QS + 64 * QT_LD;
+    LAS float* tot = (LAS float*)(VT + 128 * KT_LD); LAS float* ssq = tot + 512; LAS float* gnl = ssq + 128;
+    LAS bf16* SB = (LAS bf16*)(gnl + 256);
+    LAS bf16* GB = SB + 128 * QT_LD;
+    LAS bf16* KT = GB + 64 * QT_LD;
+    LAS float* decl = (LAS float*)(KT + 128 * KT_LD);
+    LAS bf16* RQ = QT; LAS bf16* RF = K2; LAS bf16* RV = QS;
+    const int tid = threadIdx.x, lane = tid & 63, w = tid >> 6, l15 = lane & 15, q = lane >> 4, d = tid & 127, rg = tid >> 7;
+    const int it = w & 3, vh = w >> 2;
+    const int irow = 16 * it + l15;
+    const int wgi = blockIdx.x, unit0 = (wgi >> 3) * 128 + (wgi & 7) * 16;
+    if (tid < 256) gnl[tid] = tid < 128 ? gh[tid] : gr[tid - 128];
+    u32x4 rr[6], g2r[2]; float lba, lbb;
+#define R3_FETCH(un) { const bf16* yb_ = Y0 + ((size_t)(un) << 15); const int li_ = ((((un) >> 7) & 3) << 7) + d; \
+        _Pragma("unroll") for (int c_ = 0; c_ < 2; ++c_) { rr[c_] = *(const u32x4*)(yb_ + (size_t)(tid + 512 * c_) * 8); rr[2 + c_] = *(const u32x4*)(yb_ + 8192 + (size_t)(tid + 512 * c_) * 8); \
+            rr[4 + c_] = *(const u32x4*)(yb_ + 16384 + (size_t)(tid + 512 * c_) * 8); g2r[c_] = *(const u32x4*)(yb_ + 24576 + (size_t)(tid + 512 * c_) * 8); } \
+        lba = lbraw[li_]; lbb = lbraw[512 + li_]; asm volatile("" ::: "memory"); }
+#define R3_STORE() { _Pragma("unroll") for (int c_ = 0; c_ < 2; ++c_) { const int ch_ = tid + 512 * c_; *LA_CH_LDS(RQ, ch_) = rr[c_]; *LA_CH_LDS(RF, ch_) = rr[2 + c_]; *LA_CH_LDS(RV, ch_) = rr[4 + c_]; *LA_CH_LDS(GB, ch_) = g2r[c_]; } }
+    R3_FETCH(unit0)
+    R3_STORE()
+    LaRaw R; R.lba = lba; R.lbb = lbb;
+    f32x4 sacc[8];
+    { const float* si = SR + (size_t)wgi * 16384 + (16 * w + l15) * 128 + 4 * q;
+#pragma unroll
+      for (int dt = 0; dt < 8; ++dt) sacc[dt] = *(const f32x4*)(si + 16 * dt); }
+    LA_BAR();
+    for (int c = 0; c < 16; ++c) {
+        const int unit = unit0 + c;
+        const int b = unit >> 10, hh = (unit >> 7) & 7, n = unit & 127;
+        const int row0 = b * T + n * 64;
+        { const int un = c + 1 < 16 ? unit + 1 : unit; R3_FETCH(un) }
+        la_read_col(RQ, d, rg, R.qv); la_read_col(RF, d, rg, R.f); la_read_col(RV, d, rg, R.v);
+        LA_BAR();
+        float fd[16], kk[16], qq[16];
+        la_math<true>(R, hh, fd, kk, qq);
+        float run = 1.f;
+#pragma unroll
+        for (int e = 0; e < 16; ++e) { run *= fd[e]; fd[e] = run; }
+        tot[rg * 128 + d] = run;
+        la_store_vt(R, d, rg, VT);
+#pragma unroll
+        for (int dt = 0; dt < 8; ++dt) { u32x2 o; o.x = pk2(sacc[dt][0], sacc[dt][1]); o.y = pk2(sacc[dt][2], sacc[dt][3]); *(LAS u32x2*)(SB + (16 * w + l15) * QT_LD + 16 * dt + 4 * q) = o; }
+        LA_BAR();
+        float pre = 1.f;
+#pragma unroll
+        for (int g2 = 0; g2 < 4; ++g2) { const float tv = tot[g2 * 128 + d]; if (g2 < rg) pre *= tv; }
+        const float ref = tot[d] * tot[128 + d], iref = __builtin_amdgcn_rcpf(ref), plast = ref * (tot[256 + d] * tot[384 + d]);
+        unsigned ktw[8];
+#pragma unroll
+        for (int e = 0; e < 16; ++e) { const float P = pre * fd[e], qP = qq[e] * P, kiP = kk[e] * __builtin_amdgcn_rcpf(P); const int j = 16 * rg + e;
+            QT[j * QT_LD + d] = f2bf(qP * iref); K2[j * QT_LD + d] = f2bf(kiP * ref); QS[j * QT_LD + d] = f2bf(qP);
+            const unsigned kb_ = (unsigned)f2bf(kiP * plast); if (e & 1) ktw[e >> 1] |= kb_ << 16; else ktw[e >> 1] = kb_; }
+        { LAS u32x4* dst = (LAS u32x4*)(KT + d * KT_LD + 16 * rg); dst[0] = (u32x4){ktw[0], ktw[1], ktw[2], ktw[3]}; dst[1] = (u32x4){ktw[4], ktw[5], ktw[6], ktw[7]}; }
+        if (rg == 0) decl[d] = plast;
+        LA_BAR();
+        f32x4 at[4];
+#pragma unroll
+        for (int jt = 0; jt < 4; ++jt) at[jt] = (f32x4){0.f, 0.f, 0.f, 0.f};
+#pragma unroll
+        for (int ks = 0; ks < 4; ++ks) { const bf16x8 bq = *(const LAS bf16x8*)(QT + (16 * it + l15) * QT_LD + 32 * ks + 8 * q);
+#pragma unroll
+            for (int jt = 0; jt < 4; ++jt) { const bf16x8 ak = *(const LAS bf16x8*)(K2 + (16 * jt + l15) * QT_LD + 32 * ks + 8 * q); at[jt] = MFMA16(ak, bq, at[jt]); } }
+#pragma unroll
+        for (int jt = 0; jt < 4; ++jt)
+#pragma unroll
+            for (int r = 0; r < 4; ++r) { const int j = 16 * jt + 4 * q + r; if (j > irow) at[jt][r] = 0.f; }
+        f32x4 o[4];
+#pragma unroll
+        for (int vt = 0; vt < 4; ++vt) o[vt] = (f32x4){0.f, 0.f, 0.f, 0.f};
+#pragma unroll
+        for (int k2 = 0; k2 < 2; ++k2) {
+            u32x4 pw; pw.x = pk2(at[2 * k2][0], at[2 * k2][1]); pw.y = pk2(at[2 * k2][2], at[2 * k2][3]); pw.z = pk2(at[2 * k2 + 1][0], at[2 * k2 + 1][1]); pw.w = pk2(at[2 * k2 + 1][2], at[2 * k2 + 1][3]);
+            const bf16x8 pf = __builtin_bit_cast(bf16x8, pw);
+#pragma unroll
+            for (int vt = 0; vt < 4; ++vt) { const LAS bf16* vp = VT + (64 * vh + 16 * vt + l15) * KT_LD + 32 * k2 + 4 * q;
+                const u32x2 lo = *(const LAS u32x2*)vp, hi = *(const LAS u32x2*)(vp + 16);
+                const bf16x8 av = __builtin_bit_cast(bf16x8, ((u32x4){lo.x, lo.y, hi.x, hi.y})); o[vt] = MFMA16(av, pf, o[vt]); }
+        }
+#pragma unroll
+        for (int ks = 0; ks < 4; ++ks) { const bf16x8 bq = *(const LAS bf16x8*)(QS + (16 * it + l15) * QT_LD + 32 * ks + 8 * q);
+#pragma unroll
+            for (int vt = 0; vt < 4; ++vt) { const bf16x8 as = *(const LAS bf16x8*)(SB + (64 * vh + 16 * vt + l15) * QT_LD + 32 * ks + 8 * q); o[vt] = MFMA16(as, bq, o[vt]); } }
+        float ss = 0.f;
+#pragma unroll
+        for (int vt = 0; vt < 4; ++vt) ss += (o[vt][0] * o[vt][0] + o[vt][1] * o[vt][1]) + (o[vt][2] * o[vt][2] + o[vt][3] * o[vt][3]);
+        ss += __shfl_xor(ss, 16); ss += __shfl_xor(ss, 32);
+        if (q == 0) ssq[vh * 64 + irow] = ss;
+#pragma unroll
+        for (int dt = 0; dt < 8; ++dt) { const f32x4 dv = *(const LAS f32x4*)(decl + 16 * dt + 4 * q); sacc[dt][0] *= dv.x; sacc[dt][1] *= dv.y; sacc[dt][2] *= dv.z; sacc[dt][3] *= dv.w; }
+#pragma unroll
+        for (int ks = 0; ks < 2; ++ks) { const bf16x8 bv = *(const LAS bf16x8*)(VT + (16 * w + l15) * KT_LD + 32 * ks + 8 * q);
+#pragma unroll
+            for (int dt = 0; dt < 8; ++dt) { const bf16x8 ak = *(const LAS bf16x8*)(KT + (16 * dt + l15) * KT_LD + 32 * ks + 8 * q); sacc[dt] = MFMA16(ak, bv, sacc[dt]); } }
+        LA_BAR();
+        const float rs = rsqrtf((ssq[irow] + ssq[64 + irow]) * (1.f / 128.f) + RMS_EPS);
+        const LAS float* gn = gnl + (hh < 4 ? 0 : 128);
+        bf16* op = MIX + (size_t)(row0 + irow) * D + hh * 128;
+#pragma unroll
+        for (int vt = 0; vt < 4; ++vt) { const int v0 = 64 * vh + 16 * vt + 4 * q; const f32x4 gv = *(const LAS f32x4*)(gn + v0); const u32x2 gw = *(const LAS u32x2*)(GB + irow * QT_LD + v0);
+            u32x2 ow; ow.x = pk2(o[vt][0] * rs * gv.x * siluf_(bflo(gw.x)), o[vt][1] * rs * gv.y * siluf_(bfhi(gw.x)));
+            ow.y = pk2(o[vt][2] * rs * gv.z * siluf_(bflo(gw.y)), o[vt][3] * rs * gv.w * siluf_(bfhi(gw.y))); *(u32x2*)(op + v0) = ow; }
+        LA_BAR();
+        R3_STORE()
+        R.lba = lba; R.lbb = lbb;
+        LA_BAR();
+    }
+#undef R3_FETCH
+#undef R3_STORE
+}
 constexpr int NC = 511, NCP = 512;
 DI void nsa_compress_phase(const bf16* Y1, const float* posk, const float* posv, const bf16* w1kT, const bf16* w1vT, const bf16* w2kT, const bf16* w2vT,
                            bf16* KCMP, bf16* VCMPT, LAS unsigned char* lds, int gw, int ngw, int lane) {
@@ -628,17 +815,18 @@
         const int which = task & 1, g = (task >> 1) & 1, b = (task >> 2) & 3, blk = task >> 4;
         const int t = blk * 64 + lane;
         const bf16* src = Y1 + (size_t)(b * T + t) * OINP + (which ? 1664 : 1408) + g * 64;
-        bf16* dst = (which ? VWT : VST) + (size_t)(b * 2 + g) * 64 * T + t;
+        bf16* dst = (which ? VWT : VST) + (size_t)(b * 2 + g) * 64 * T + (t & ~1);
         u32x4 v[8];
 #pragma unroll
         for (int c = 0; c < 8; ++c) v[c] = *(const u32x4*)(src + 8 * c);
-#pragma unroll
-        for (int c = 0; c < 8; ++c) {
-            dst[(size_t)(8 * c + 0) * T] = (bf16)(v[c].x & 0xffff); dst[(size_t)(8 * c + 1) * T] = (bf16)(v[c].x >> 16);
-            dst[(size_t)(8 * c + 2) * T] = (bf16)(v[c].y & 0xffff); dst[(size_t)(8 * c + 3) * T] = (bf16)(v[c].y >> 16);
-            dst[(size_t)(8 * c + 4) * T] = (bf16)(v[c].z & 0xffff); dst[(size_t)(8 * c + 5) * T] = (bf16)(v[c].z >> 16);
-            dst[(size_t)(8 * c + 6) * T] = (bf16)(v[c].w & 0xffff); dst[(size_t)(8 * c + 7) * T] = (bf16)(v[c].w >> 16);
-        }
+        const bool odd = lane & 1;
+#pragma unroll
+        for (int c = 0; c < 8; ++c)
+#pragma unroll
+            for (int i = 0; i < 4; ++i) { const unsigned wd = v[c][i]; const int w = 4 * c + i;
+                const unsigned recv = (unsigned)__shfl_xor((int)(odd ? (wd & 0xffffu) : (wd >> 16)), 1);
+                const unsigned outw = odd ? (recv | (wd & 0xffff0000u)) : ((wd & 0xffffu) | (recv << 16));
+                *(unsigned*)(dst + (size_t)(2 * w + (odd ? 1 : 0)) * T) = outw; }
     }
 }
 #define LDS_BAR() do { asm volatile("s_waitcnt lgkmcnt(0)" ::: "memory"); __builtin_amdgcn_s_barrier(); asm volatile("" ::: "memory"); } while (0)
@@ -658,18 +846,33 @@
     *(LAS u32x2*)(Vb + r * TL + g32 + p0) = (u32x2){vr.x, vr.y}; *(LAS u32x2*)(Vb + r * TL + g32 + p1) = (u32x2){vr.z, vr.w};
 }
 DI void tile_scores(const LAS bf16* Kb, const bf16x8 (&qf)[2], int l15, int q, f32x4 (&sc)[4]) {
+    bf16x8 a[4][2];
+#pragma unroll
+    for (int x = 0; x < 4; ++x)
+#pragma unroll
+        for (int ks = 0; ks < 2; ++ks) a[x][ks] = *(const LAS bf16x8*)(Kb + (16 * x + l15) * TL + 32 * ks + 8 * q);
+    __builtin_amdgcn_s_setprio(1);
 #pragma unroll
     for (int x = 0; x < 4; ++x) { sc[x] = (f32x4){0.f, 0.f, 0.f, 0.f};
 #pragma unroll
-        for (int ks = 0; ks < 2; ++ks) { const bf16x8 a = *(const LAS bf16x8*)(Kb + (16 * x + l15) * TL + 32 * ks + 8 * q); sc[x] = MFMA16(a, qf[ks], sc[x]); } }
-}
-DI void tile_pv(const LAS bf16* Vb, const float (&p)[16], f32x4 (&acc)[4], int l15, int q) {
+        for (int ks = 0; ks < 2; ++ks) sc[x] = MFMA16(a[x][ks], qf[ks], sc[x]); }
+    __builtin_amdgcn_s_setprio(0);
+}
+template <bool ROWSUM = false>
+DI void tile_pv(const LAS bf16* Vb, const float (&p)[16], f32x4 (&acc)[4], int l15, int q, f32x4* accs = nullptr) {
 #pragma unroll
     for (int k2 = 0; k2 < 2; ++k2) {
         u32x4 pw; pw.x = pk2(p[8 * k2], p[8 * k2 + 1]); pw.y = pk2(p[8 * k2 + 2], p[8 * k2 + 3]); pw.z = pk2(p[8 * k2 + 4], p[8 * k2 + 5]); pw.w = pk2(p[8 * k2 + 6], p[8 * k2 + 7]);
         const bf16x8 pf = __builtin_bit_cast(bf16x8, pw);
-#pragma unroll
-        for (int dt = 0; dt < 4; ++dt) { const bf16x8 av = *(const LAS bf16x8*)(Vb + (16 * dt + l15) * TL + 32 * k2 + 8 * q); acc[dt] = MFMA16(av, pf, acc[dt]); }
+        bf16x8 av[4];
+#pragma unroll
+        for (int dt = 0; dt < 4; ++dt) av[dt] = *(const LAS bf16x8*)(Vb + (16 * dt + l15) * TL + 32 * k2 + 8 * q);
+        __builtin_amdgcn_s_setprio(1);
+#pragma unroll
+        for (int dt = 0; dt < 4; ++dt) acc[dt] = MFMA16(av[dt], pf, acc[dt]);
+        if (ROWSUM) { const u32x4 ow = {0x3f803f80u, 0x3f803f80u, 0x3f803f80u, 0x3f803f80u};
+            *accs = MFMA16(__builtin_bit_cast(bf16x8, ow), pf, *accs); }
+        __builtin_amdgcn_s_setprio(0);
     }
 }
 template <bool MASKED, int KS>
@@ -691,10 +894,10 @@
     return psa + psb;
 }
 template <bool MASKED>
-DI void tile_step(const LAS bf16* Kb, const LAS bf16* Vb, const bf16x8 (&qf)[2], f32x4 (&acc)[4], float& lp, int d0, float slope2, unsigned lim, bool extra, int l15, int q) {
+DI void tile_step(const LAS bf16* Kb, const LAS bf16* Vb, const bf16x8 (&qf)[2], f32x4 (&acc)[4], f32x4& lp, int d0, float slope2, unsigned lim, bool extra, int l15, int q) {
     f32x4 sc[4]; tile_scores(Kb, qf, l15, q, sc);
-    float p[16]; lp += tile_probs<MASKED, 1>(sc, p, d0, slope2, lim, extra);
-    tile_pv(Vb, p, acc, l15, q);
+    float p[16]; (void)tile_probs<MASKED, 1>(sc, p, d0, slope2, lim, extra);
+    tile_pv<true>(Vb, p, acc, l15, q, &lp);
 }
 DI void nsa_attn_phase(const bf16* Y1, const bf16* KCMP, const bf16* VCMPT, const bf16* VST, const bf16* VWT, bf16* MIX, LAS unsigned char* lds) {
     LAS bf16* KB0 = (LAS bf16*)lds;
@@ -718,17 +921,24 @@
             FETCH(i_ + 4, kr0, vr0) FETCH(i_ + 5, kr1, vr1) \
             LDS_BAR(); } \
         if (i_ < (n)) { COMP1(i_) LDS_BAR(); } }
-    for (int u = blockIdx.x; u < NB * 2 * (T / 16); u += gridDim.x) {
+    constexpr int NUNITS = NB * 2 * (T / 16);
+#define NSA_TILE(u_, tile_) { tile_ = (u_) >> 3; \
+        if ((int)gridDim.x == 256) { const int wq_ = (int)blockIdx.x >> 3, k_ = (u_) >> 8;        \
+            tile_ = k_ < 2 ? 2 * wq_ + k_ : (k_ < 9 ? 64 + 7 * wq_ + (k_ - 2) : 511 - (7 * wq_ + (k_ - 9))); } }
+    bf16x8 qfN[2]; unsigned glN[3];
+#define NSA_FETCH_Q(u_) { const int b_ = (u_) & 3, g_ = ((u_) >> 2) & 1; int tile_; NSA_TILE(u_, tile_) const size_t row_ = (size_t)b_ * T + tile_ * 16 + l15; const int h_ = g_ * 8 + w; \
+        qfN[0] = *(const bf16x8*)(Y1 + row_ * OINP + h_ * 64 + 8 * q); qfN[1] = *(const bf16x8*)(Y1 + row_ * OINP + h_ * 64 + 32 + 8 * q); \
+        const bf16* gl_ = Y1 + row_ * OINP + 1792 + h_ * 3; glN[0] = gl_[0]; glN[1] = gl_[1]; glN[2] = gl_[2]; asm volatile("" ::: "memory"); }
+    if ((int)blockIdx.x < NUNITS) NSA_FETCH_Q((int)blockIdx.x)
+    for (int u = blockIdx.x; u < NUNITS; u += gridDim.x) {
         const int b = u & 3, g = (u >> 2) & 1;
-        int tile = u >> 3;
-        if ((int)gridDim.x == 256) { const int wq = (int)blockIdx.x >> 3, k = u >> 8; tile = k < 8 ? 8 * wq + k : 512 - 8 * (wq + 1) + (k - 8); }
+        int tile; NSA_TILE(u, tile)
         const int t0 = tile * 16, qblk = t0 >> 6;
         const int h = g * 8 + w; const float slope = exp2f(-0.5f * (float)(h + 1)), slope2 = slope * LOG2E;
         const int t = t0 + l15; const size_t row = (size_t)b * T + t;
-        bf16x8 qf[2];
-        qf[0] = *(const bf16x8*)(Y1 + row * OINP + h * 64 + 8 * q); qf[1] = *(const bf16x8*)(Y1 + row * OINP + h * 64 + 32 + 8 * q);
-        const bf16* gl = Y1 + row * OINP + 1792 + h * 3;
-        const float g0 = sigmoidf_(bf2f(gl[0])), g1 = sigmoidf_(bf2f(gl[1])), g2 = sigmoidf_(bf2f(gl[2]));
+        bf16x8 qf[2]; qf[0] = qfN[0]; qf[1] = qfN[1];
+        const float g0 = sigmoidf_(bf2f((bf16)glN[0])), g1 = sigmoidf_(bf2f((bf16)glN[1])), g2 = sigmoidf_(bf2f((bf16)glN[2]));
+        { const int un_ = u + (int)gridDim.x < NUNITS ? u + (int)gridDim.x : u; NSA_FETCH_Q(un_) }
         f32x4 ot[4];
         u32x4 kr0, vr0, kr1, vr1;
         {
@@ -810,7 +1020,7 @@
         LDS_BAR();
         {
             const bf16* kb = Y1 + (size_t)b * T * OINP + 1280 + g * 64; const bf16* vt = VST + (size_t)(b * 2 + g) * 64 * T;
-            float lp = 0.f; f32x4 acc[4];
+            f32x4 lp = {0.f, 0.f, 0.f, 0.f}; f32x4 acc[4];
 #pragma unroll
             for (int dt = 0; dt < 4; ++dt) acc[dt] = (f32x4){0.f, 0.f, 0.f, 0.f};
 #define SEL_FETCH(idx, KR, VR) { const int i2_ = (idx) < nsel ? (idx) : nsel - 1; const int j2_ = (int)__builtin_amdgcn_readfirstlane((int)blist[i2_]); tile_fetch(kb + (size_t)(64 * j2_) * OINP, OINP, vt + 64 * j2_, T, tid, KR, VR); }
@@ -830,14 +1040,14 @@
 #undef SEL_PREP
 #undef SEL_COMP1
 #undef SEL_COMP2
-            float l = lp; l += __shfl_xor(l, 16); l += __shfl_xor(l, 32);
+            const float l = lp[0];
             const float sc = l > 0.f ? g1 / l : 0.f;
 #pragma unroll
             for (int dt = 0; dt < 4; ++dt) { ot[dt][0] += sc * acc[dt][0]; ot[dt][1] += sc * acc[dt][1]; ot[dt][2] += sc * acc[dt][2]; ot[dt][3] += sc * acc[dt][3]; }
         }
         {
             const bf16* kb = Y1 + (size_t)b * T * OINP + 1536 + g * 64; const bf16* vt = VWT + (size_t)(b * 2 + g) * 64 * T;
-            float lp = 0.f; f32x4 acc[4];
+            f32x4 lp = {0.f, 0.f, 0.f, 0.f}; f32x4 acc[4];
 #pragma unroll
             for (int dt = 0; dt < 4; ++dt) acc[dt] = (f32x4){0.f, 0.f, 0.f, 0.f};
             int kstart = t0 - 511; kstart = kstart < 0 ? 0 : (kstart & ~63);
@@ -855,7 +1065,7 @@
 #undef WIN_INT
 #undef WIN_COMP1
 #undef WIN_COMP2
-            float l = lp; l += __shfl_xor(l, 16); l += __shfl_xor(l, 32);
+            const float l = lp[0];
             const float sc = l > 0.f ? g2 / l : 0.f;
 #pragma unroll
             for (int dt = 0; dt < 4; ++dt) { ot[dt][0] += sc * acc[dt][0]; ot[dt][1] += sc * acc[dt][1]; ot[dt][2] += sc * acc[dt][2]; ot[dt][3] += sc * acc[dt][3]; }
@@ -867,13 +1077,15 @@
 #undef KSLOT
 #undef VSLOT
 #undef PAIR_PIPE
+#undef NSA_TILE
+#undef NSA_FETCH_Q
 }
 struct Args { const float* in[19]; float* out; unsigned char* ws; int ph_lo, ph_hi; };
 constexpr int N_PHASES = 18;
-template <class Epi>
+template <class Epi, bool ALIGN = true>
 DI void run_gemm(LAS unsigned char* lds, const bf16* A, const bf16* Bt, int N, int K, const Epi& E) {
     pg8::Gemm g{A, Bt, M, N, K}; pg8::StaticOrder S; S.init(M, N, (int)gridDim.x, (int)blockIdx.x);
-    pg8::gemm_phase<Epi, pg8::StaticOrder, true, true>(lds, g, S, E);
+    pg8::gemm_phase<Epi, pg8::StaticOrder, ALIGN, true>(lds, g, S, E);
 }
 __global__ void __launch_bounds__(512, 2) mega(Args a) {
     extern __shared__ __attribute__((aligned(16))) unsigned char lds_raw[];
@@ -908,7 +1120,7 @@
 #define HB WSP(WS_HB)
     const int lo = a.ph_lo, hi = a.ph_hi;
 #define PH(k) if (lo <= (k) && (k) < hi)
-#define SEAM(k) if (lo <= (k) && (k) + 1 < hi && hi > 0) { if (a.ph_lo < 0) grid.sync();   xcd_barrier(xbar); }
+#define SEAM(k) if (lo <= (k) && (k) + 1 < hi && hi > 0) { if ((k) == 0 && a.ph_lo < 0) grid.sync();   xcd_barrier(xbar); }
     PH(0) {
         LAS float* scr = (LAS float*)(lds + wave * 8448);
         constexpr int I0 = 2048, I1 = 512, I2 = 1024, I3 = 512, I4 = 2816, I5 = 1408, I6 = 64, I7 = 2;
@@ -931,11 +1143,11 @@
     SEAM(0);
     PH(1) { EpiStoreLA E{Y}; run_gemm(lds, HN, W_EIN, EIN, 1024, E); }
     SEAM(1);
-    PH(2) { la_state_phase(Y, a.in[5], ST, DEC, lds); }
+    PH(2) { if (gridDim.x == 256) la_range_state(Y, a.in[5], (float*)ST, DEC, lds); else la_state_phase(Y, a.in[5], ST, DEC, lds); }
     SEAM(2);
-    PH(3) { la_scan_phase(ST, DEC); }
+    PH(3) { if (gridDim.x == 256) la_range_scan((float*)ST, DEC); else la_scan_phase(ST, DEC); }
     SEAM(3);
-    PH(4) { la_out_phase(Y, a.in[5], ST, a.in[6], a.in[7], HN, lds); }
+    PH(4) { if (gridDim.x == 256) la_range_out(Y, a.in[5], (const float*)ST, a.in[6], a.in[7], HN, lds); else la_out_phase(Y, a.in[5], ST, a.in[6], a.in[7], HN, lds); }
     SEAM(4);
     PH(5) { EpiResid<false, false> E{a.in[0], nullptr, nullptr, HB, RS}; run_gemm(lds, HN, W_EOUT, 1024, 1024, E); }
     SEAM(5);
@@ -943,7 +1155,7 @@
     SEAM(7);
     PH(8) { EpiResid<true, false> E{nullptr, HB, nullptr, HB, RS + 16 * M}; run_gemm(lds, Y, W_DN, 1024, FF, E); }
     SEAM(8);
-    PH(10) { EpiStore E{Y, OINP, RS + 16 * M}; run_gemm(lds, HB, W_OIN, OINP, 1024, E); }
+    PH(10) { EpiStore E{Y, OINP, RS + 16 * M, OIN}; run_gemm(lds, HB, W_OIN, OINP, 1024, E); }
     SEAM(10);
     PH(11) { nsa_compress_phase(Y, a.in[10], a.in[11], W1K, W1V, W2K, W2V, KCMP, VCMPT, lds, gw, ngw, lane); nsa_vt_phase(Y, VST, VWT, gw, ngw, lane); }
     SEAM(11);
```

After: 2.474 ms. 5.6% less time.
